# Kernel tuning notes

Hardware: AMD Instinct MI355X
Metric: run time of the kernel (lower is better)

Reference implementation:

```python
"""Hybrid decoder trunk: DEPTH post-norm (DeepNorm) layers, each
  x <- LN(alpha*x + 0.5*SwiGLU_1(x))                 (macaron half-step FFN)
  x <- LN(alpha*x + HybridMixer(x))                  (three parallel causal token mixers)
  x <- LN(alpha*x + 0.5*SwiGLU_2(x))                 (macaron half-step FFN)
HybridMixer: one combined input projection -> [A: LongNet dilated sliding-window attention |
B: sliding-window GQA with attention sinks | C: DSA indexer + top-k sparse MQA attention |
per-branch gate logits]; each branch -> D_MODEL by its own projection, merged by per-channel
sigmoid gates (Griffin-style), then one output projection.
Inputs: x (BATCH, SEQ, D_MODEL) f32, positions (BATCH, SEQ) int32, per-layer weights stacked on a
leading DEPTH axis. Output: (BATCH, SEQ, D_MODEL).
"""
import jax, jax.numpy as jnp
from jax import lax
import numpy as np

D_MODEL = 1024
BATCH = 16
SEQ = 2048
DEPTH = 4

HEAD_DIM = 64
ROPE_THETA = 10000.0
A_HEADS = 8
A_CONFIGS = ((128, 1), (512, 4), (2048, 16))
B_HEADS = 8
B_KV_HEADS = 2
B_WINDOW = 128
C_HEADS = 8
IDX_HEADS = 8
IDX_DIM = 64
TOPK_MAX = 256
QUERY_BLOCK = 128
BAND_BLOCK = 128
D_FF = 2816
LN_EPS = 1e-5
DN_ALPHA = (2 * DEPTH) ** 0.25
DN_BETA = (8 * DEPTH) ** -0.25

A_W = A_HEADS * HEAD_DIM
B_QW = B_HEADS * HEAD_DIM
B_KW = B_KV_HEADS * HEAD_DIM
C_W = C_HEADS * HEAD_DIM
IN_SIZES = (A_W, A_W, A_W,
            B_QW, B_KW, B_KW,
            C_W, HEAD_DIM, HEAD_DIM,
            IDX_HEADS * IDX_DIM, IDX_DIM, IDX_HEADS,
            D_MODEL, D_MODEL, D_MODEL)
D_IN = sum(IN_SIZES)


def layer_norm(x, g, b):
    xf = x.astype(jnp.float32)
    mu = xf.mean(-1, keepdims=True)
    var = jnp.square(xf - mu).mean(-1, keepdims=True)
    y = (xf - mu) * lax.rsqrt(var + LN_EPS)
    return (y * g.astype(jnp.float32) + b.astype(jnp.float32)).astype(x.dtype)


def rope_tables(positions, dim):
    inv = ROPE_THETA ** (-jnp.arange(0, dim, 2, dtype=jnp.float32) / dim)
    ang = positions.astype(jnp.float32)[..., None] * inv
    return jnp.cos(ang), jnp.sin(ang)


def apply_rope(t, cos, sin):
    tf = t.astype(jnp.float32)
    t1, t2 = jnp.split(tf, 2, axis=-1)
    c = cos[:, :, None, :]
    s = sin[:, :, None, :]
    return jnp.concatenate([t1 * c - t2 * s, t2 * c + t1 * s], axis=-1).astype(t.dtype)


def swiglu(x, w_in, w_out):
    gate, up = jnp.split(x @ w_in, 2, axis=-1)
    return (jax.nn.silu(gate) * up) @ w_out


def banded_attention(q, k, v, max_dist, sink=None):
    """Causal band attention in blocks of BAND_BLOCK queries, each reading its own and the previous key block.
    q: (N, L, H, Dh); k, v: (N, L, G, Dh), H = G*R (grouped heads). Query t reads keys s with
    0 <= t - s <= max_dist (max_dist <= BAND_BLOCK). Optional per-head sink logit joins the normaliser.
    Returns out (N, L, H, Dh) and log of the softmax denominator (N, L, H) in float32."""
    n, l, h, dh = q.shape
    g = k.shape[2]
    r = h // g
    blk = BAND_BLOCK
    nb = -(-l // blk)
    pad = nb * blk - l
    qp = jnp.pad(q, ((0, 0), (0, pad), (0, 0), (0, 0))).reshape(n, nb, blk, g, r, dh)

    def kv_blocks(t):
        tp = jnp.pad(t, ((0, 0), (blk, pad), (0, 0), (0, 0))).reshape(n, nb + 1, blk, g, dh)
        return jnp.concatenate([tp[:, :-1], tp[:, 1:]], axis=2)

    kb, vb = kv_blocks(k), kv_blocks(v)
    s = jnp.einsum('nbqgrd,nbkgd->nbgrqk', qp, kb, preferred_element_type=jnp.float32) * (dh ** -0.5)
    qi = jnp.arange(blk)[:, None]
    kj = jnp.arange(2 * blk)[None, :]
    dist = qi + blk - kj
    kpos = jnp.arange(nb)[:, None, None] * blk - blk + kj[None]
    valid = (dist >= 0) & (dist <= max_dist) & (kpos >= 0)
    s = jnp.where(valid[:, None, None], s, -jnp.inf)
    m = s.max(-1)
    if sink is not None:
        sk = sink.astype(jnp.float32).reshape(g, r)[:, :, None]
        m = jnp.maximum(m, sk)
    p = jnp.exp(s - m[..., None])
    den = p.sum(-1)
    if sink is not None:
        den = den + jnp.exp(sk - m)
    o = jnp.einsum('nbgrqk,nbkgd->nbqgrd', p.astype(v.dtype), vb, preferred_element_type=jnp.float32)
    o = o / den.transpose(0, 1, 4, 2, 3)[..., None]
    o = o.reshape(n, nb * blk, h, dh)[:, :l].astype(q.dtype)
    lse = (m + jnp.log(den)).transpose(0, 1, 4, 2, 3).reshape(n, nb * blk, h)[:, :l]
    return o, lse


def dilated_attention(q, k, v):
    """LongNet mixture of dilations, causal. For each (window, dilation) the query at t reads keys
    t, t-d, t-2d, ... down to t-window, gathered by stride (residue classes mod d become contiguous
    sequences, where the pattern is a band of window/d). Outputs combined per position and head with
    weights proportional to each configuration's softmax denominator.
    q, k, v: (B, S, H, Dh) with rotary applied; S divisible by every dilation."""
    b, s, h, dh = q.shape
    outs, lses = [], []
    for window, dil in A_CONFIGS:
        def fold(t):
            return t.reshape(b, s // dil, dil, h, dh).transpose(0, 2, 1, 3, 4).reshape(b * dil, s // dil, h, dh)
        o, lse = banded_attention(fold(q), fold(k), fold(v), window // dil)
        outs.append(o.reshape(b, dil, s // dil, h, dh).transpose(0, 2, 1, 3, 4).reshape(b, s, h, dh))
        lses.append(lse.reshape(b, dil, s // dil, h).transpose(0, 2, 1, 3).reshape(b, s, h))
    wts = jax.nn.softmax(jnp.stack(lses, 0), axis=0)
    o = jnp.einsum('cbsh,cbshd->bshd', wts, jnp.stack(outs, 0).astype(jnp.float32))
    return o.astype(q.dtype)


def dsa_attention(q, k, v, q_idx, k_idx, w_idx):
    """DSA: lightning indexer I[t,s] = sum_h w[t,h] relu(q_idx[t,h].k_idx[s]) over causal keys, keep the
    top k_sel keys per query, gather them and run softmax attention (MQA: keys/values shared by heads).
    q: (B, S, H, Dh); k, v: (B, S, Dh); q_idx: (B, S, Hi, Di); k_idx: (B, S, Di); w_idx: (B, S, Hi)."""
    b, s, h, dh = q.shape
    k_sel = min(TOPK_MAX, s // 4)
    nq = s // QUERY_BLOCK
    key_pos = jnp.arange(s)
    gather = jax.vmap(lambda t, ix: t[ix])

    def block(i):
        start = i * QUERY_BLOCK
        qb = lax.dynamic_slice_in_dim(q, start, QUERY_BLOCK, axis=1)
        qib = lax.dynamic_slice_in_dim(q_idx, start, QUERY_BLOCK, axis=1)
        wb = lax.dynamic_slice_in_dim(w_idx, start, QUERY_BLOCK, axis=1)
        qpos = start + jnp.arange(QUERY_BLOCK)
        causal = key_pos[None, :] <= qpos[:, None]
        dots = jnp.einsum('bqhd,bsd->bqhs', qib, k_idx, preferred_element_type=jnp.float32)
        score = jnp.einsum('bqhs,bqh->bqs', jax.nn.relu(dots), wb.astype(jnp.float32))
        score = jnp.where(causal[None], score, -jnp.inf)
        _, idx = lax.top_k(score, k_sel)
        sel_valid = idx <= qpos[None, :, None]
        kg = gather(k, idx)
        vg = gather(v, idx)
        att = jnp.einsum('bqhd,bqkd->bhqk', qb, kg, preferred_element_type=jnp.float32) * (dh ** -0.5)
        att = jnp.where(sel_valid[:, None], att, -jnp.inf)
        p = jax.nn.softmax(att, axis=-1)
        return jnp.einsum('bhqk,bqkd->bqhd', p.astype(v.dtype), vg,
                          preferred_element_type=jnp.float32).astype(q.dtype)

    out = lax.map(block, jnp.arange(nq))
    return out.transpose(1, 0, 2, 3, 4).reshape(b, s, h, dh)


def hybrid_mixer(x, cos, sin, w_in, sink_b, w_br_a, w_br_b, w_br_c, w_out):
    b, s, _ = x.shape
    proj = x @ w_in
    splits = [int(c) for c in np.cumsum(IN_SIZES)[:-1]]
    (qa, ka, va, qb, kb, vb, qc, kc, vc, qi, ki, wi, ga, gb, gc) = jnp.split(proj, splits, axis=-1)

    def heads(t, nh):
        return t.reshape(b, s, nh, -1)

    o_a = dilated_attention(apply_rope(heads(qa, A_HEADS), cos, sin),
                            apply_rope(heads(ka, A_HEADS), cos, sin),
                            heads(va, A_HEADS)).reshape(b, s, A_W)
    o_b, _ = banded_attention(apply_rope(heads(qb, B_HEADS), cos, sin),
                              apply_rope(heads(kb, B_KV_HEADS), cos, sin),
                              heads(vb, B_KV_HEADS), B_WINDOW - 1, sink_b)
    o_b = o_b.reshape(b, s, B_QW)
    o_c = dsa_attention(apply_rope(heads(qc, C_HEADS), cos, sin),
                        apply_rope(heads(kc, 1), cos, sin)[:, :, 0],
                        vc,
                        apply_rope(heads(qi, IDX_HEADS), cos, sin),
                        apply_rope(heads(ki, 1), cos, sin)[:, :, 0],
                        wi).reshape(b, s, C_W)
    merged = (jax.nn.sigmoid(ga) * (o_a @ w_br_a)
              + jax.nn.sigmoid(gb) * (o_b @ w_br_b)
              + jax.nn.sigmoid(gc) * (o_c @ w_br_c))
    return merged @ w_out


def setup_inputs(seed: int = 0) -> dict:
    key = jax.random.key(seed)
    ks = jax.random.split(key, 16)
    f32 = jnp.float32

    def nrm(k, shape, scale):
        return jax.random.normal(k, shape, f32) * scale

    x = jax.random.normal(ks[0], (BATCH, SEQ, D_MODEL), f32)
    offs = jax.random.randint(ks[1], (BATCH, 1), 0, 4096, dtype=jnp.int32)
    positions = jnp.arange(SEQ, dtype=jnp.int32)[None, :] + offs
    return {
        "x": x,
        "positions": positions,
        "w_in": nrm(ks[2], (DEPTH, D_MODEL, D_IN), D_MODEL ** -0.5),
        "sink_b": nrm(ks[3], (DEPTH, B_HEADS), 0.5),
        "w_br_a": nrm(ks[4], (DEPTH, A_W, D_MODEL), A_W ** -0.5),
        "w_br_b": nrm(ks[5], (DEPTH, B_QW, D_MODEL), B_QW ** -0.5),
        "w_br_c": nrm(ks[6], (DEPTH, C_W, D_MODEL), C_W ** -0.5),
        "w_out": nrm(ks[7], (DEPTH, D_MODEL, D_MODEL), D_MODEL ** -0.5 * DN_BETA),
        "ffn1_in": nrm(ks[8], (DEPTH, D_MODEL, 2 * D_FF), D_MODEL ** -0.5),
        "ffn1_out": nrm(ks[9], (DEPTH, D_FF, D_MODEL), D_FF ** -0.5 * DN_BETA),
        "ffn2_in": nrm(ks[10], (DEPTH, D_MODEL, 2 * D_FF), D_MODEL ** -0.5),
        "ffn2_out": nrm(ks[11], (DEPTH, D_FF, D_MODEL), D_FF ** -0.5 * DN_BETA),
        "ln_g": 1.0 + nrm(ks[12], (DEPTH, 3, D_MODEL), 0.02),
        "ln_b": nrm(ks[13], (DEPTH, 3, D_MODEL), 0.02),
    }


def reference(x, positions, w_in, sink_b, w_br_a, w_br_b, w_br_c, w_out,
              ffn1_in, ffn1_out, ffn2_in, ffn2_out, ln_g, ln_b):
    cos, sin = rope_tables(positions, HEAD_DIM)
    for l in range(DEPTH):
        x = layer_norm(DN_ALPHA * x + 0.5 * swiglu(x, ffn1_in[l], ffn1_out[l]), ln_g[l, 0], ln_b[l, 0])
        x = layer_norm(DN_ALPHA * x + hybrid_mixer(x, cos, sin, w_in[l], sink_b[l], w_br_a[l],
                                                   w_br_b[l], w_br_c[l], w_out[l]),
                       ln_g[l, 1], ln_b[l, 1])
        x = layer_norm(DN_ALPHA * x + 0.5 * swiglu(x, ffn2_in[l], ffn2_out[l]), ln_g[l, 2], ln_b[l, 2])
    return x
```

## Files before the change

### kernel.hip

```cpp
#define BAND_NQ 4
#include <hip/hip_runtime.h>
#include <hip/hip_cooperative_groups.h>
#include <cstdio>
#include <cstdint>
namespace cg = cooperative_groups;

#ifndef MK_MULTI
#define MK_MULTI 0
#endif

constexpr int T_ = 32768, D_ = 1024, FF_ = 2816, SEQ_ = 2048, NB_ = 16, DEPTH_ = 4;
constexpr int NP_ = 3584, NG_ = 3072, NO_ = 1536, DIN_ = 6600;
constexpr float LN_EPS_ = 1e-5f;
constexpr float ALPHA_ = 1.6817928305074292f;
constexpr float SC2_ = 0.125f * 1.4426950408889634f;
constexpr int PC_QA = 0, PC_KA = 512, PC_QB = 1024, PC_QC = 1536, PC_QI = 2048, PC_KB = 2560, PC_KC = 2688, PC_KI = 2752, PC_VA = 2816, PC_VB = 3328, PC_VC = 3456, PC_WI = 3520;
constexpr int SC_QA = 0, SC_KA = 512, SC_VA = 1024, SC_QB = 1536, SC_KB = 2048, SC_VB = 2176, SC_QC = 2304, SC_KC = 2816, SC_VC = 2880, SC_QI = 2944, SC_KI = 3456, SC_WI = 3520, SC_G = 3528;

constexpr size_t MiB = 1u << 20;
constexpr size_t WS_STATS = 0;
constexpr size_t WS_ROPE  = 8 * MiB;
constexpr size_t WS_LNV   = 16 * MiB;
constexpr size_t WS_AUX   = WS_LNV + 8192;
constexpr int AUX_G1 = 0, AUX_B1 = 5632, AUX_G3 = 11264, AUX_B3 = 14848, AUX_G4 = 18432, AUX_B4 = 21504, AUX_G7 = 24576, AUX_B7 = 30208, AUX_END = 35840;
constexpr size_t WS_LSE   = 17 * MiB;
constexpr size_t WS_YB    = 20 * MiB;
constexpr size_t WS_W     = 84 * MiB;
constexpr size_t WE_1 = 0, WE_2 = WE_1 + (size_t)5632 * 1024, WE_3 = WE_2 + (size_t)1024 * 2816, WE_4 = WE_3 + (size_t)3584 * 1024, WE_5 = WE_4 + (size_t)3072 * 1024,
                 WE_6 = WE_5 + (size_t)3072 * 512, WE_7 = WE_6 + (size_t)1024 * 1024, WE_8 = WE_7 + (size_t)5632 * 1024, WE_END = WE_8 + (size_t)1024 * 2816;
static_assert(WE_END * 2 <= 52 * MiB, "weights");
constexpr size_t WS_BIG   = 136 * MiB;
constexpr size_t WS_OBUF  = 360 * MiB;
constexpr size_t WS_ACX   = 456 * MiB;
constexpr size_t WS_END   = 520 * MiB;
static_assert(WS_AUX + AUX_END * 4 <= WS_LSE && WS_LSE + 3 * MiB <= WS_YB && WS_BIG + (size_t)T_ * NP_ * 2 <= WS_OBUF, "ws map");

#define LAS __attribute__((address_space(3)))
typedef unsigned short bf16_t;
typedef short bf16x8 __attribute__((ext_vector_type(8)));
typedef short s16x4 __attribute__((ext_vector_type(4)));
typedef float f32x4 __attribute__((ext_vector_type(4)));
typedef float f32x2 __attribute__((ext_vector_type(2)));
typedef unsigned u32x4 __attribute__((ext_vector_type(4)));
typedef unsigned u32x2 __attribute__((ext_vector_type(2)));
__device__ __forceinline__ unsigned f2bf(float f) { unsigned u = __float_as_uint(f); return (u + 0x7fffu + ((u >> 16) & 1u)) >> 16; }
__device__ __forceinline__ float bf2f(unsigned v) { return __uint_as_float(v << 16); }
typedef __bf16 bf16x2_t __attribute__((ext_vector_type(2)));
__device__ __forceinline__ unsigned cvt_pk_bf16(float lo, float hi) { const f32x2 v = {lo, hi}; const bf16x2_t b = __builtin_convertvector(v, bf16x2_t); return __builtin_bit_cast(unsigned, b); }
__device__ __forceinline__ float fast_exp2(float x) { return __builtin_amdgcn_exp2f(x); }
__device__ __forceinline__ float fast_rcp(float x) { return __builtin_amdgcn_rcpf(x); }
__device__ __forceinline__ float xmax16(float v) { const auto r = __builtin_amdgcn_permlane16_swap(__float_as_uint(v), __float_as_uint(v), false, false); return fmaxf(__uint_as_float(r[0]), __uint_as_float(r[1])); }
__device__ __forceinline__ float xmax32(float v) { const auto r = __builtin_amdgcn_permlane32_swap(__float_as_uint(v), __float_as_uint(v), false, false); return fmaxf(__uint_as_float(r[0]), __uint_as_float(r[1])); }
__device__ __forceinline__ float xsum16(float v) { const auto r = __builtin_amdgcn_permlane16_swap(__float_as_uint(v), __float_as_uint(v), false, false); return __uint_as_float(r[0]) + __uint_as_float(r[1]); }
__device__ __forceinline__ float xsum32(float v) { const auto r = __builtin_amdgcn_permlane32_swap(__float_as_uint(v), __float_as_uint(v), false, false); return __uint_as_float(r[0]) + __uint_as_float(r[1]); }
__device__ __forceinline__ float sigmoid_f(float x) { return fast_rcp(1.0f + fast_exp2(-1.4426950408889634f * x)); }
__device__ __forceinline__ void row_stats(const float* st, int row, int fq, float& mu, float& rstd) {
    const f32x4* p = (const f32x4*)(st + (size_t)row * 32 + fq * 8);
    const f32x4 a = p[0], b = p[1];
    float s1 = (a[0] + a[2]) + (b[0] + b[2]), s2 = (a[1] + a[3]) + (b[1] + b[3]);
    s1 = xsum32(xsum16(s1)); s2 = xsum32(xsum16(s2));
    mu = s1 * (1.0f / 1024.0f); const float var = fmaxf(s2 * (1.0f / 1024.0f) - mu * mu, 0.f); rstd = rsqrtf(var + LN_EPS_);
}

namespace pg8 {
#define PG8_LAS __attribute__((address_space(3)))
constexpr int BM = 256, BK = 64, HALF = 128, HTB = HALF * BK * 2, STAGE_BYTES = 8 * HTB, NXCD = 8, WGM = 8;
__host__ __device__ __forceinline__ int lds_byte(int r, int c) { const int st = (r >> 4) * 2 + (c >> 5), rr = r & 15, cc = c & 31, ob = rr * 64 + cc * 2; return st * 1024 + (ob ^ (((ob >> 9) & 1) << 5)); }
__host__ __device__ __forceinline__ void stage_rc(int b, int& R, int& C) { const int st = b / 1024, sb = b % 1024, swz = sb ^ (((sb >> 9) & 1) << 5); R = (st >> 1) * 16 + swz / 64; C = (st & 1) * 32 + (swz % 64) / 2; }
__host__ __device__ __forceinline__ int perm32(int rho) { const int n = rho >> 4, i = rho & 15; return 8 * (i >> 2) + 4 * n + (i & 3); }
struct Unit { int pm, pn, ac; };
struct Gemm { const bf16_t* A; const bf16_t* Bt; int lda, K; };
struct StaticOrder {
    int nM, nN, nwg, G, c;
    __device__ void init(int M, int N, int G_, int c_) { nM = M / BM; nN = N / BM; nwg = nM * nN; G = G_; c = c_; }
    __device__ bool next(int i, Unit& u) const {
        const long L = (long)i * G + c; if (L >= nwg) return false;
        int wgid = (int)L; { const int q = nwg / NXCD, r = nwg % NXCD, xcd = wgid % NXCD, off = wgid / NXCD; wgid = (xcd < r ? xcd * (q + 1) : r * (q + 1) + (xcd - r) * q) + off; }
        const int nig = WGM * nN, gid = wgid / nig, fm = gid * WGM, gsz = (nM - fm) < WGM ? (nM - fm) : WGM;
        u.pm = fm + ((wgid % nig) % gsz); u.pn = (wgid % nig) / gsz; u.ac = 0; return true;
    }
    __device__ __forceinline__ void a_ready(const Unit&) const {}
    __device__ __forceinline__ void done(const Unit&) const {}
};
struct BranchOrder {
    StaticOrder so;
    __device__ void init(int G_, int c_) { so.init(T_, 1024, G_, c_); }
    __device__ bool next(int i, Unit& u) const { const int br = i % 3; if (!so.next(i / 3, u)) return false; u.pn += 4 * br; u.ac = br * 512 * 2; return true; }
    __device__ __forceinline__ void a_ready(const Unit&) const {}
    __device__ __forceinline__ void done(const Unit&) const {}
};
template <class Epi, class Sched, bool ALIGN_EPI = false, bool SP2 = false>
__device__ __forceinline__ void gemm_phase(PG8_LAS unsigned char* lds, const Gemm g, const Sched& S, const Epi& E) {
    int tid_ = threadIdx.x; asm volatile("" : "+v"(tid_));
    const int tid = tid_, wid = __builtin_amdgcn_readfirstlane(tid >> 6), lane = tid & 63, wr = wid >> 2, wc = wid & 3, fr = lane & 15, fq = lane >> 4;
    const int K = g.K, nt = K / BK, LDA = g.lda;
    unsigned voffA[2], voffB[2];
#pragma unroll
    for (int i = 0; i < 2; ++i) { int R, C; stage_rc(tid * 16 + i * 8192, R, C); const int Rb = Epi::PERM ? ((R & ~31) + perm32(R & 31)) : R;
        voffA[i] = (unsigned)(R * LDA + C) * 2u; voffB[i] = (unsigned)(Rb * K + C) * 2u; }
    const size_t kstep = (size_t)(BK * 2);
    const size_t hstepB = (size_t)HALF * K * 2, hstepA = (size_t)HALF * LDA * 2;
    const size_t tstepA = 2 * hstepA, tstepB = 2 * hstepB;
    const unsigned ldsw = (unsigned)wid * 1024u;
    const int aoff = lds_byte(wr * 64 + fr, fq * 8), boff = lds_byte(wc * 32 + fr, fq * 8);
#define PG8_SA(b, h) (((b) * 2 + (h)) * HTB)
#define PG8_SB(b, h) ((4 + (b) * 2 + (h)) * HTB)
#define PG8_STAGE(bufoff, gbase, voff) do { _Pragma("unroll") for (int _i = 0; _i < 2; ++_i) \
        __builtin_amdgcn_global_load_lds((const unsigned*)((const char*)(gbase) + (voff)[_i]), (PG8_LAS unsigned*)(lds + (bufoff) + ldsw + _i * 8192), 16, 0, 0); } while (0)
#define PG8_LDA(dst, b, h) do { _Pragma("unroll") for (int m = 0; m < 4; ++m) _Pragma("unroll") for (int k = 0; k < 2; ++k) dst[m][k] = *(const PG8_LAS bf16x8*)(lds + PG8_SA(b, h) + aoff + m * 2048 + k * 1024); } while (0)
#define PG8_LDB(dst, b, h) do { _Pragma("unroll") for (int n = 0; n < 2; ++n) _Pragma("unroll") for (int k = 0; k < 2; ++k) dst[n][k] = *(const PG8_LAS bf16x8*)(lds + PG8_SB(b, h) + boff + n * 2048 + k * 1024); } while (0)
#define PG8_MMA(ai, bj, At, Bt) do { __builtin_amdgcn_s_setprio(1); _Pragma("unroll") for (int m = 0; m < 4; ++m) _Pragma("unroll") for (int n = 0; n < 2; ++n) _Pragma("unroll") for (int k = 0; k < 2; ++k) \
        acc[ai][bj][m][n] = __builtin_amdgcn_mfma_f32_16x16x32_bf16(Bt[n][k], At[m][k], acc[ai][bj][m][n], 0, 0, 0); __builtin_amdgcn_s_setprio(0); } while (0)
#define PG8_WAIT_V(n) asm volatile("s_waitcnt vmcnt(" #n ")" ::: "memory")
#define PG8_WAIT_L(n) asm volatile("s_waitcnt lgkmcnt(" #n ")" ::: "memory")
#define PG8_BAR __builtin_amdgcn_s_barrier()
#define PG8_SCHED __builtin_amdgcn_sched_barrier(0)
    Unit cur, nxt; int ui = 0;
    if (!S.next(0, cur)) return;
    f32x4 acc[2][2][4][2];
#pragma unroll
    for (int a = 0; a < 2; ++a)
#pragma unroll
        for (int b = 0; b < 2; ++b)
#pragma unroll
            for (int m = 0; m < 4; ++m)
#pragma unroll
                for (int n = 0; n < 2; ++n) acc[a][b][m][n] = (f32x4){0.f, 0.f, 0.f, 0.f};
    bf16x8 At[4][2], B0[2][2], B1[2][2];
    const char* cA = (const char*)g.A + (size_t)cur.pm * tstepA + cur.ac; const char* cB = (const char*)g.Bt + (size_t)cur.pn * tstepB;
    S.a_ready(cur);
    if constexpr (SP2) {
        PG8_STAGE(PG8_SB(0, 0), cB, voffB); PG8_STAGE(PG8_SB(0, 1), cB + hstepB, voffB); PG8_STAGE(PG8_SA(0, 0), cA, voffA); PG8_STAGE(PG8_SA(0, 1), cA + hstepA, voffA);
        if (wr == 1) PG8_BAR;
        PG8_WAIT_V(2); PG8_BAR;
        PG8_STAGE(PG8_SB(1, 0), cB + kstep, voffB); PG8_STAGE(PG8_SA(1, 0), cA + kstep, voffA); PG8_STAGE(PG8_SB(1, 1), cB + hstepB + kstep, voffB);
        PG8_WAIT_V(6); PG8_BAR;
    } else {
        PG8_STAGE(PG8_SB(0, 0), cB, voffB); PG8_STAGE(PG8_SA(0, 0), cA, voffA); PG8_STAGE(PG8_SB(0, 1), cB + hstepB, voffB); PG8_STAGE(PG8_SA(0, 1), cA + hstepA, voffA);
        if (wr == 1) PG8_BAR;
        PG8_WAIT_V(4); PG8_BAR;
        PG8_STAGE(PG8_SB(1, 0), cB + kstep, voffB); PG8_STAGE(PG8_SA(1, 0), cA + kstep, voffA); PG8_STAGE(PG8_SB(1, 1), cB + hstepB + kstep, voffB);
        PG8_WAIT_V(6); PG8_BAR;
    }
    for (;;) {
        const bool has_next = S.next(ui + 1, nxt);
        const char* nA = has_next ? (const char*)g.A + (size_t)nxt.pm * tstepA + nxt.ac : cA; const char* nB = has_next ? (const char*)g.Bt + (size_t)nxt.pn * tstepB : cB;
        for (int t = 0; t < nt; t += 2) {
            if constexpr (Epi::MIDK) { if (t == 8 || t == 16) E.mid(acc, cur, t, wr, wc, fr, fq); }
            const bool last = (t == nt - 2);
            const char* a1 = cA + (size_t)(t + 1) * kstep;
            const char* a2 = last ? nA : cA + (size_t)(t + 2) * kstep; const char* b2 = last ? nB : cB + (size_t)(t + 2) * kstep;
            const char* a3 = a2 + kstep; const char* b3 = b2 + kstep;
            if (last && has_next) S.a_ready(nxt);
            if constexpr (SP2) {
            PG8_LDB(B0, 0, 0); PG8_LDB(B1, 0, 1); PG8_SCHED; PG8_LDA(At, 0, 0); PG8_STAGE(PG8_SA(1, 1), a1 + hstepA, voffA);
            PG8_WAIT_V(8); PG8_WAIT_L(0); PG8_BAR; PG8_MMA(0, 0, At, B0); PG8_MMA(0, 1, At, B1); PG8_BAR; PG8_SCHED;
            PG8_LDA(At, 0, 1); PG8_STAGE(PG8_SB(0, 0), b2, voffB); PG8_STAGE(PG8_SB(0, 1), b2 + hstepB, voffB); PG8_STAGE(PG8_SA(0, 0), a2, voffA);
            PG8_WAIT_V(8); PG8_WAIT_L(0); PG8_BAR; PG8_MMA(1, 0, At, B0); PG8_MMA(1, 1, At, B1); PG8_BAR; PG8_SCHED;
            PG8_LDB(B0, 1, 0); PG8_LDB(B1, 1, 1); PG8_SCHED; PG8_LDA(At, 1, 0); PG8_STAGE(PG8_SA(0, 1), a2 + hstepA, voffA);
            PG8_WAIT_V(8); PG8_WAIT_L(0); PG8_BAR; PG8_MMA(0, 0, At, B0); PG8_MMA(0, 1, At, B1); PG8_BAR; PG8_SCHED;
            PG8_LDA(At, 1, 1); PG8_STAGE(PG8_SB(1, 0), b3, voffB); PG8_STAGE(PG8_SB(1, 1), b3 + hstepB, voffB); PG8_STAGE(PG8_SA(1, 0), a3, voffA);
            PG8_WAIT_V(8); PG8_WAIT_L(0); PG8_BAR; PG8_MMA(1, 0, At, B0); PG8_MMA(1, 1, At, B1); PG8_BAR; PG8_SCHED;
            } else {
            PG8_LDB(B0, 0, 0); PG8_SCHED; PG8_LDA(At, 0, 0); PG8_STAGE(PG8_SA(1, 1), a1 + hstepA, voffA);
            PG8_WAIT_L(8); PG8_BAR; PG8_WAIT_L(0); PG8_MMA(0, 0, At, B0); PG8_BAR; PG8_SCHED;
            PG8_LDB(B1, 0, 1); PG8_STAGE(PG8_SB(0, 0), b2, voffB);
            PG8_BAR; PG8_WAIT_L(0); PG8_MMA(0, 1, At, B1); PG8_BAR;
            PG8_LDA(At, 0, 1); PG8_STAGE(PG8_SA(0, 0), a2, voffA);
            PG8_BAR; PG8_WAIT_L(0); PG8_MMA(1, 0, At, B0); PG8_BAR; PG8_SCHED;
            PG8_STAGE(PG8_SB(0, 1), b2 + hstepB, voffB);
            PG8_WAIT_V(6); PG8_BAR; PG8_MMA(1, 1, At, B1); PG8_BAR;
            PG8_LDB(B0, 1, 0); PG8_SCHED; PG8_LDA(At, 1, 0); PG8_STAGE(PG8_SA(0, 1), a2 + hstepA, voffA);
            PG8_WAIT_L(8); PG8_BAR; PG8_WAIT_L(0); PG8_MMA(0, 0, At, B0); PG8_BAR; PG8_SCHED;
            PG8_LDB(B1, 1, 1); PG8_STAGE(PG8_SB(1, 0), b3, voffB);
            PG8_BAR; PG8_WAIT_L(0); PG8_MMA(0, 1, At, B1); PG8_BAR;
            PG8_LDA(At, 1, 1); PG8_STAGE(PG8_SA(1, 0), a3, voffA);
            PG8_BAR; PG8_WAIT_L(0); PG8_MMA(1, 0, At, B0); PG8_BAR; PG8_SCHED;
            PG8_STAGE(PG8_SB(1, 1), b3 + hstepB, voffB);
            PG8_WAIT_V(6); PG8_BAR; PG8_MMA(1, 1, At, B1); PG8_BAR;
            }
        }
        if constexpr (ALIGN_EPI) { if (wr == 0) PG8_BAR; }
        if constexpr (!Epi::AFTER_DRAIN) { E(acc, cur, wr, wc, fr, fq); S.done(cur); }
        if (!has_next) break;
#pragma unroll
        for (int a = 0; a < 2; ++a)
#pragma unroll
            for (int b = 0; b < 2; ++b)
#pragma unroll
                for (int m = 0; m < 4; ++m)
#pragma unroll
                    for (int n = 0; n < 2; ++n) acc[a][b][m][n] = (f32x4){0.f, 0.f, 0.f, 0.f};
        cur = nxt; cA = nA; cB = nB; ++ui;
        if constexpr (ALIGN_EPI) { if (wr == 1) PG8_BAR; }
    }
    PG8_WAIT_V(0);
    if constexpr (!ALIGN_EPI) { if (wr == 0) PG8_BAR; }
    PG8_BAR;
    if constexpr (Epi::AFTER_DRAIN) { E.fused(acc, cur, wr, wc, fr, fq, lds, wid, lane); S.done(cur); }
#undef PG8_SA
#undef PG8_SB
#undef PG8_STAGE
#undef PG8_LDA
#undef PG8_LDB
#undef PG8_MMA
#undef PG8_WAIT_V
#undef PG8_WAIT_L
#undef PG8_BAR
#undef PG8_SCHED
}
}

__device__ __forceinline__ u32x4 pack8(const f32x4 a, const f32x4 b) { u32x4 w; w.x = cvt_pk_bf16(a[0], a[1]); w.y = cvt_pk_bf16(a[2], a[3]); w.z = cvt_pk_bf16(b[0], b[1]); w.w = cvt_pk_bf16(b[2], b[3]); return w; }
__device__ __forceinline__ void unpack8(const u32x4 w, f32x4& a, f32x4& b) {
    a[0] = __uint_as_float(w.x << 16); a[1] = __uint_as_float(w.x & 0xffff0000u); a[2] = __uint_as_float(w.y << 16); a[3] = __uint_as_float(w.y & 0xffff0000u);
    b[0] = __uint_as_float(w.z << 16); b[1] = __uint_as_float(w.z & 0xffff0000u); b[2] = __uint_as_float(w.w << 16); b[3] = __uint_as_float(w.w & 0xffff0000u); }
__device__ __forceinline__ f32x4 silu_mul(const f32x4 g, const f32x4 u) { f32x4 r;
#pragma unroll
    for (int e = 0; e < 4; ++e) r[e] = g[e] * sigmoid_f(g[e]) * u[e];
    return r; }

__device__ __forceinline__ void row_stats4(const float* st, int rowb, int fq, float (&mu)[4], float (&rs)[4]) {
    f32x4 a[4], b[4];
#pragma unroll
    for (int m = 0; m < 4; ++m) { const f32x4* p = (const f32x4*)(st + (size_t)(rowb + m * 16) * 32 + fq * 8); a[m] = p[0]; b[m] = p[1]; }
#pragma unroll
    for (int m = 0; m < 4; ++m) { float s1 = (a[m][0] + a[m][2]) + (b[m][0] + b[m][2]), s2 = (a[m][1] + a[m][3]) + (b[m][1] + b[m][3]);
        s1 = xsum32(xsum16(s1)); s2 = xsum32(xsum16(s2));
        const float mm = s1 * (1.0f / 1024.0f); mu[m] = mm; rs[m] = rsqrtf(fmaxf(s2 * (1.0f / 1024.0f) - mm * mm, 0.f) + LN_EPS_); }
    asm volatile("" ::: "memory");
}
struct EpiSwiglu {
    static constexpr bool PERM = true, AFTER_DRAIN = false, MIDK = false;
    bf16_t* H; const float* st; const float* gW; const float* bW;
    __device__ __forceinline__ void operator()(const f32x4 (&acc)[2][2][4][2], const pg8::Unit& u, int wr, int wc, int fr, int fq) const {
        const int row0 = u.pm * 256 + wr * 64 + fr, cl = wc * 32 + fq * 8, cB0 = u.pn * 256 + cl;
#pragma unroll
        for (int ai = 0; ai < 2; ++ai) { float mu4[4], rs4[4]; row_stats4(st, row0 + ai * 128, fq, mu4, rs4);
#pragma unroll
            for (int m = 0; m < 4; ++m) { const int row = row0 + ai * 128 + m * 16; const float mu = mu4[m], rs = rs4[m];
                f32x4 g0[2], g1[2], b0[2], b1[2];
#pragma unroll
                for (int n = 0; n < 2; ++n) { g0[n] = *(const f32x4*)(gW + cB0 + 4 * n); g1[n] = *(const f32x4*)(gW + cB0 + 128 + 4 * n); b0[n] = *(const f32x4*)(bW + cB0 + 4 * n); b1[n] = *(const f32x4*)(bW + cB0 + 128 + 4 * n); }
                f32x4 h[2];
#pragma unroll
                for (int n = 0; n < 2; ++n) { const f32x4 zg = (acc[ai][0][m][n] - g0[n] * mu) * rs + b0[n], zu = (acc[ai][1][m][n] - g1[n] * mu) * rs + b1[n]; h[n] = silu_mul(zg, zu); }
                *(u32x4*)(H + (size_t)row * FF_ + u.pn * 128 + cl) = pack8(h[0], h[1]); asm volatile("" ::: "memory"); } }
    }
};
struct EpiResid {
    static constexpr bool PERM = true, AFTER_DRAIN = false, MIDK = false;
    const float* Yin; float* Y; bf16_t* Yb; const float* stp; float* stn; const float* g; const float* b; float sc;
    __device__ __forceinline__ void operator()(const f32x4 (&acc)[2][2][4][2], const pg8::Unit& u, int wr, int wc, int fr, int fq) const {
        const int row0 = u.pm * 256 + wr * 64 + fr, col0 = u.pn * 256 + wc * 32 + fq * 8;
#pragma unroll
        for (int ai = 0; ai < 2; ++ai) { float mu4[4], rs4[4]; row_stats4(stp, row0 + ai * 128, fq, mu4, rs4);
#pragma unroll
            for (int m = 0; m < 4; ++m) { const int row = row0 + ai * 128 + m * 16; const float mu = mu4[m], rs = rs4[m];
                float s1 = 0.f, s2 = 0.f;
#pragma unroll
                for (int bj = 0; bj < 2; ++bj) { float* yp = Y + (size_t)row * D_ + col0 + bj * 128; const float* yi = Yin + (size_t)row * D_ + col0 + bj * 128; f32x4 v[2];
#pragma unroll
                    for (int n = 0; n < 2; ++n) { const f32x4 yo = *(const f32x4*)(yi + 4 * n), gvv = *(const f32x4*)(g + col0 + bj * 128 + 4 * n), bvv = *(const f32x4*)(b + col0 + bj * 128 + 4 * n); v[n] = (((yo - mu) * rs) * gvv + bvv) * ALPHA_ + acc[ai][bj][m][n] * sc;
                        *(f32x4*)(yp + 4 * n) = v[n]; s1 += (v[n][0] + v[n][1]) + (v[n][2] + v[n][3]); s2 += (v[n][0] * v[n][0] + v[n][1] * v[n][1]) + (v[n][2] * v[n][2] + v[n][3] * v[n][3]); }
                    *(u32x4*)(Yb + (size_t)row * D_ + col0 + bj * 128) = pack8(v[0], v[1]); }
                s1 = xsum32(xsum16(s1)); s2 = xsum32(xsum16(s2));
                if (fq == 0) *(f32x2*)(stn + (size_t)row * 32 + (u.pn * 4 + wc) * 2) = (f32x2){s1, s2}; asm volatile("" ::: "memory"); } }
    }
};
struct EpiProj {
    static constexpr bool PERM = true, AFTER_DRAIN = false, MIDK = false;
    bf16_t* P; const float* st; const float* gW; const float* bW; const float* cosT; const float* sinT;
    __device__ __forceinline__ void operator()(const f32x4 (&acc)[2][2][4][2], const pg8::Unit& u, int wr, int wc, int fr, int fq) const {
        const int row0 = u.pm * 256 + wr * 64 + fr, cl = wc * 32 + fq * 8, cB0 = u.pn * 256 + cl;
        const bool rope = u.pn < 11, qsc = (u.pn < 2) || (u.pn >= 4 && u.pn < 8);
#pragma unroll
        for (int ai = 0; ai < 2; ++ai) { float mu4[4], rs4[4]; row_stats4(st, row0 + ai * 128, fq, mu4, rs4);
#pragma unroll
          for (int mh = 0; mh < 2; ++mh) { f32x4 cv[2][2], sv[2][2];
            if (rope) {
#pragma unroll
                for (int mm = 0; mm < 2; ++mm)
#pragma unroll
                    for (int n = 0; n < 2; ++n) { const size_t ro = (size_t)(row0 + ai * 128 + (2 * mh + mm) * 16) * 32 + fq * 8 + 4 * n; cv[mm][n] = *(const f32x4*)(cosT + ro); sv[mm][n] = *(const f32x4*)(sinT + ro); } }
#pragma unroll
            for (int mm = 0; mm < 2; ++mm) { const int m = 2 * mh + mm; const int row = row0 + ai * 128 + m * 16; const float mu = mu4[m], rs = rs4[m];
                f32x4 g0[2], g1[2], b0[2], b1[2];
#pragma unroll
                for (int n = 0; n < 2; ++n) { g0[n] = *(const f32x4*)(gW + cB0 + 4 * n); g1[n] = *(const f32x4*)(gW + cB0 + 128 + 4 * n); b0[n] = *(const f32x4*)(bW + cB0 + 4 * n); b1[n] = *(const f32x4*)(bW + cB0 + 128 + 4 * n); }
                f32x4 t1[2], t2[2];
#pragma unroll
                for (int n = 0; n < 2; ++n) { t1[n] = (acc[ai][0][m][n] - g0[n] * mu) * rs + b0[n]; t2[n] = (acc[ai][1][m][n] - g1[n] * mu) * rs + b1[n]; }
                bf16_t* pr = P + (size_t)row * NP_ + u.pn * 256;
                if (rope) { f32x4 o1[2], o2[2];
#pragma unroll
                    for (int n = 0; n < 2; ++n) { const f32x4 c = cv[mm][n], s = sv[mm][n];
                        o1[n] = t1[n] * c - t2[n] * s; o2[n] = t2[n] * c + t1[n] * s; }
                    if (qsc) { o1[0] *= SC2_; o1[1] *= SC2_; o2[0] *= SC2_; o2[1] *= SC2_; }
                    *(u32x4*)(pr + wc * 64 + fq * 8) = pack8(o1[0], o1[1]); *(u32x4*)(pr + wc * 64 + 32 + fq * 8) = pack8(o2[0], o2[1]);
                } else { *(u32x4*)(pr + cl) = pack8(t1[0], t1[1]); *(u32x4*)(pr + 128 + cl) = pack8(t2[0], t2[1]); } asm volatile("" ::: "memory"); } } }
    }
};
struct EpiGate {
    static constexpr bool PERM = true, AFTER_DRAIN = false, MIDK = false;
    bf16_t* G; const float* st; const float* gW; const float* bW;
    __device__ __forceinline__ void operator()(const f32x4 (&acc)[2][2][4][2], const pg8::Unit& u, int wr, int wc, int fr, int fq) const {
        const int row0 = u.pm * 256 + wr * 64 + fr, cl = wc * 32 + fq * 8, cB0 = u.pn * 256 + cl;
#pragma unroll
        for (int ai = 0; ai < 2; ++ai) { float mu4[4], rs4[4]; row_stats4(st, row0 + ai * 128, fq, mu4, rs4);
#pragma unroll
            for (int m = 0; m < 4; ++m) { const int row = row0 + ai * 128 + m * 16; const float mu = mu4[m], rs = rs4[m];
#pragma unroll
                for (int bj = 0; bj < 2; ++bj) { f32x4 z[2];
#pragma unroll
                    for (int n = 0; n < 2; ++n) { z[n] = (acc[ai][bj][m][n] - *(const f32x4*)(gW + cB0 + bj * 128 + 4 * n) * mu) * rs + *(const f32x4*)(bW + cB0 + bj * 128 + 4 * n);
#pragma unroll
                        for (int e = 0; e < 4; ++e) z[n][e] = sigmoid_f(z[n][e]); }
                    *(u32x4*)(G + (size_t)row * NG_ + cB0 + bj * 128) = pack8(z[0], z[1]); } asm volatile("" ::: "memory"); } }
    }
};
struct EpiBranch {
    static constexpr bool PERM = true, AFTER_DRAIN = false, MIDK = true;
    const bf16_t* G; bf16_t* Mg;
    __device__ __forceinline__ void mid(f32x4 (&acc)[2][2][4][2], const pg8::Unit& u, int t, int wr, int wc, int fr, int fq) const {
        const int brd = (t >> 3) - 1;
        int fr_ = fr; asm volatile("" : "+v"(fr_));
        const int row0 = u.pm * 256 + wr * 64 + fr_, col0 = u.pn * 256 + wc * 32 + fq * 8;
#pragma unroll
        for (int ai = 0; ai < 2; ++ai)
#pragma unroll
            for (int m = 0; m < 4; ++m) { const bf16_t* gp = G + (size_t)(row0 + ai * 128 + m * 16) * NG_ + brd * 1024 + col0;
#pragma unroll
                for (int bj = 0; bj < 2; ++bj)
#pragma unroll
                    for (int n = 0; n < 2; ++n) { const u32x2 x = *(const u32x2*)(gp + bj * 128 + 4 * n), y = *(const u32x2*)(gp + 1024 + bj * 128 + 4 * n);
                        acc[ai][bj][m][n][0] *= __uint_as_float(x.x << 16) * fast_rcp(fmaxf(__uint_as_float(y.x << 16), 1e-30f)); acc[ai][bj][m][n][1] *= __uint_as_float(x.x & 0xffff0000u) * fast_rcp(fmaxf(__uint_as_float(y.x & 0xffff0000u), 1e-30f));
                        acc[ai][bj][m][n][2] *= __uint_as_float(x.y << 16) * fast_rcp(fmaxf(__uint_as_float(y.y << 16), 1e-30f)); acc[ai][bj][m][n][3] *= __uint_as_float(x.y & 0xffff0000u) * fast_rcp(fmaxf(__uint_as_float(y.y & 0xffff0000u), 1e-30f));
                        asm volatile("" ::: "memory"); } }
    }
    __device__ __forceinline__ void operator()(const f32x4 (&acc)[2][2][4][2], const pg8::Unit& u, int wr, int wc, int fr, int fq) const {
        const int row0 = u.pm * 256 + wr * 64 + fr, col0 = u.pn * 256 + wc * 32 + fq * 8;
#pragma unroll
        for (int ai = 0; ai < 2; ++ai)
#pragma unroll
            for (int m = 0; m < 4; ++m) { const int row = row0 + ai * 128 + m * 16;
#pragma unroll
                for (int bj = 0; bj < 2; ++bj) { f32x4 ga, gb; unpack8(*(const u32x4*)(G + (size_t)row * NG_ + 2048 + col0 + bj * 128), ga, gb);
                    *(u32x4*)(Mg + (size_t)row * D_ + col0 + bj * 128) = pack8(ga * acc[ai][bj][m][0], gb * acc[ai][bj][m][1]); }
                asm volatile("" ::: "memory"); }
    }
};

#ifndef DSA1_REPS
#define DSA1_REPS 1
#endif
#ifndef DSA3_REPS
#define DSA3_REPS 1
#endif
#define MFMA16(a, b, c) __builtin_amdgcn_mfma_f32_16x16x32_bf16((a), (b), (c), 0, 0, 0)
typedef short v4i16_t __attribute__((ext_vector_type(4)));
__device__ __forceinline__ s16x4 tr_read(LAS unsigned char* p) { return __builtin_bit_cast(s16x4, __builtin_amdgcn_ds_read_tr16_b64_v4i16((LAS v4i16_t*)p)); }
struct KVRegs { bf16x8 ka[2], kb[2]; u32x4 v[4]; };
__device__ __forceinline__ void kv_load(KVRegs& r, const bf16_t* kbase, size_t kst, const bf16_t* vbase, int s, int lane) {
    const int li = lane & 15, g4 = lane >> 4;
    const bf16_t* k0 = kbase + (size_t)(32 * s + li) * kst + 8 * g4;
    r.ka[0] = *(const bf16x8*)k0; r.ka[1] = *(const bf16x8*)(k0 + 32);
    const bf16_t* k1 = k0 + 16 * kst;
    r.kb[0] = *(const bf16x8*)k1; r.kb[1] = *(const bf16x8*)(k1 + 32);
    const bf16_t* vp = vbase + (size_t)(32 * s + (lane >> 1)) * kst + (lane & 1) * 32;
#pragma unroll
    for (int i = 0; i < 4; ++i) r.v[i] = *(const u32x4*)(vp + 8 * i);
}
struct BandMask { int k0, iq, W; __device__ __forceinline__ float operator()(int ko, float s) const { return ((unsigned)(iq - (k0 + ko)) <= (unsigned)W) ? s : -INFINITY; } };
struct SelMask { unsigned w; __device__ __forceinline__ float operator()(int ko, float s) const { const int mk = (int)(w << (31 - ko)) >> 31; return __uint_as_float((__float_as_uint(s) & (unsigned)mk) | (0xff800000u & ~(unsigned)mk)); } };
template <class MaskF>
__device__ __forceinline__ void attn_step(const KVRegs& r, const bf16x8 (&bq)[2], LAS unsigned char* vl, int lane, const MaskF mask, float& m, float& l, f32x4 (&o)[4]) {
    const int g4 = lane >> 4;
    { LAS unsigned char* wp = vl + (lane >> 1) * 128 + (lane & 1) * 64;
#pragma unroll
      for (int i = 0; i < 4; ++i) *(LAS u32x4*)(wp + 16 * i) = r.v[i]; }
    f32x4 sa = (f32x4){0.f, 0.f, 0.f, 0.f}, sb = (f32x4){0.f, 0.f, 0.f, 0.f};
    sa = MFMA16(r.ka[0], bq[0], sa); sa = MFMA16(r.ka[1], bq[1], sa);
    sb = MFMA16(r.kb[0], bq[0], sb); sb = MFMA16(r.kb[1], bq[1], sb);
    float x[8];
#pragma unroll
    for (int e = 0; e < 4; ++e) { x[e] = mask(4 * g4 + e, sa[e]); x[4 + e] = mask(16 + 4 * g4 + e, sb[e]); }
    float tm = fmaxf(fmaxf(fmaxf(x[0], x[1]), fmaxf(x[2], x[3])), fmaxf(fmaxf(x[4], x[5]), fmaxf(x[6], x[7])));
    tm = xmax32(xmax16(tm));
    const float mn = fmaxf(m, tm);
    if (__ballot(mn > m)) { const float al = fast_exp2(m - mn); l *= al;
#pragma unroll
        for (int db = 0; db < 4; ++db) o[db] = o[db] * al; }
    m = mn;
    float p[8], ps = 0.f;
#pragma unroll
    for (int e = 0; e < 8; ++e) { p[e] = fast_exp2(x[e] - mn); ps += p[e]; }
    l += ps;
    u32x4 pw; pw.x = cvt_pk_bf16(p[0], p[1]); pw.y = cvt_pk_bf16(p[2], p[3]); pw.z = cvt_pk_bf16(p[4], p[5]); pw.w = cvt_pk_bf16(p[6], p[7]);
    const bf16x8 pf = __builtin_bit_cast(bf16x8, pw);
    asm volatile("s_waitcnt lgkmcnt(0)" ::: "memory");
    LAS unsigned char* rd = vl + (4 * g4 + ((lane & 15) >> 2)) * 128 + (lane & 3) * 8;
#pragma unroll
    for (int db = 0; db < 4; ++db) { const s16x4 t0 = tr_read(rd + db * 32), t1 = tr_read(rd + 16 * 128 + db * 32);
        const bf16x8 vf = (bf16x8){t0[0], t0[1], t0[2], t0[3], t1[0], t1[1], t1[2], t1[3]};
        o[db] = MFMA16(vf, pf, o[db]); }
    asm volatile("s_waitcnt lgkmcnt(0)" ::: "memory");
}
__device__ __forceinline__ void attn_store(const f32x4 (&o)[4], float inv, bf16_t* op, int g4) {
#pragma unroll
    for (int db = 0; db < 4; ++db) { u32x2 w; w.x = cvt_pk_bf16(o[db][0] * inv, o[db][1] * inv); w.y = cvt_pk_bf16(o[db][2] * inv, o[db][3] * inv); *(u32x2*)(op + 16 * db + 4 * g4) = w; }
}
struct BandGen { int iq, W; __device__ __forceinline__ BandMask operator()(int s) const { return BandMask{32 * s, iq, W}; } };
struct SelGen { const LAS unsigned char* row; __device__ __forceinline__ SelMask operator()(int s) const { return SelMask{*(const LAS unsigned*)(row + 4 * s)}; } };
template <class Gen>
__device__ __forceinline__ void attn_loop(const bf16_t* kbase, size_t kst, const bf16_t* vbase, int s_lo, int s_hi, const bf16x8 (&bq)[2], LAS unsigned char* vl, int lane, const Gen gen, float& m, float& l, f32x4 (&o)[4]) {
    KVRegs kv[4];
    kv_load(kv[0], kbase, kst, vbase, s_lo, lane);
    if (s_lo + 1 <= s_hi) kv_load(kv[1], kbase, kst, vbase, s_lo + 1, lane);
    if (s_lo + 2 <= s_hi) kv_load(kv[2], kbase, kst, vbase, s_lo + 2, lane);
    for (int s = s_lo; s <= s_hi; s += 4) {
#pragma unroll
        for (int j = 0; j < 4; ++j) {
            if (s + j <= s_hi) {
                if (s + j + 3 <= s_hi) kv_load(kv[(j + 3) & 3], kbase, kst, vbase, s + j + 3, lane);
                attn_step(kv[j], bq, vl, lane, gen(s + j), m, l, o);
            }
        }
    }
}
template <int NQ>
__device__ __forceinline__ void band_step(const KVRegs& r, const bf16x8 (&bq)[NQ][2], LAS unsigned char* vl, int lane, int s, int q0, int W, float (&m)[NQ], float (&l)[NQ], f32x4 (&o)[NQ][4]) {
    const int g4 = lane >> 4, qi = lane & 15;
    { LAS unsigned char* wp = vl + (lane >> 1) * 128 + (lane & 1) * 64;
#pragma unroll
      for (int i = 0; i < 4; ++i) *(LAS u32x4*)(wp + 16 * i) = r.v[i]; }
    asm volatile("s_waitcnt lgkmcnt(0)" ::: "memory");
    bf16x8 vf[4];
    { LAS unsigned char* rd = vl + (4 * g4 + (qi >> 2)) * 128 + (lane & 3) * 8;
#pragma unroll
      for (int db = 0; db < 4; ++db) { const s16x4 t0 = tr_read(rd + db * 32), t1 = tr_read(rd + 16 * 128 + db * 32);
          vf[db] = (bf16x8){t0[0], t0[1], t0[2], t0[3], t1[0], t1[1], t1[2], t1[3]}; } }
#pragma unroll
    for (int g = 0; g < NQ; ++g) {
        const int qlo = q0 + 16 * g;
        if (32 * s <= qlo + 15 && 32 * s + 31 >= qlo - W) {
            f32x4 sa = (f32x4){0.f, 0.f, 0.f, 0.f}, sb = (f32x4){0.f, 0.f, 0.f, 0.f};
            sa = MFMA16(r.ka[0], bq[g][0], sa); sa = MFMA16(r.ka[1], bq[g][1], sa);
            sb = MFMA16(r.kb[0], bq[g][0], sb); sb = MFMA16(r.kb[1], bq[g][1], sb);
            const BandMask mask{32 * s, qlo + qi, W};
            float x[8];
#pragma unroll
            for (int e = 0; e < 4; ++e) { x[e] = mask(4 * g4 + e, sa[e]); x[4 + e] = mask(16 + 4 * g4 + e, sb[e]); }
            float tm = fmaxf(fmaxf(fmaxf(x[0], x[1]), fmaxf(x[2], x[3])), fmaxf(fmaxf(x[4], x[5]), fmaxf(x[6], x[7])));
            tm = xmax32(xmax16(tm));
            const float mn = fmaxf(m[g], tm);
            if (__ballot(mn > m[g])) { const float al = fast_exp2(m[g] - mn); l[g] *= al;
#pragma unroll
                for (int db = 0; db < 4; ++db) o[g][db] = o[g][db] * al; }
            m[g] = mn;
            float pp[8], ps = 0.f;
#pragma unroll
            for (int e = 0; e < 8; ++e) { pp[e] = fast_exp2(x[e] - mn); ps += pp[e]; }
            l[g] += ps;
            u32x4 pw; pw.x = cvt_pk_bf16(pp[0], pp[1]); pw.y = cvt_pk_bf16(pp[2], pp[3]); pw.z = cvt_pk_bf16(pp[4], pp[5]); pw.w = cvt_pk_bf16(pp[6], pp[7]);
            const bf16x8 pf = __builtin_bit_cast(bf16x8, pw);
#pragma unroll
            for (int db = 0; db < 4; ++db) o[g][db] = MFMA16(vf[db], pf, o[g][db]);
        }
    }
}
template <int NQ>
__device__ __forceinline__ void band_unit(int u, const bf16_t* P, bf16_t* OB, bf16_t* ACX, float* LSE, const float* sink, LAS unsigned char* vl, int lane_in) {
    int lane = lane_in; asm volatile("" : "+v"(lane));
    constexpr int UQ = 16 * NQ, TPS = SEQ_ / UQ, UPC = NB_ * 8 * TPS;
    static_assert(UPC == 4096, "unit order below assumes 64-query units");
    const int q_ = u >> 11, cfg = q_ & 3, rr = (u & 2047) + 2048 * (q_ >> 2), b = rr / (8 * TPS), h = (rr / TPS) & 7, ts = rr % TPS;
    const int d = (cfg == 1) ? 4 : (cfg == 2) ? 16 : 1, tpc = TPS / d, cls = ts / tpc, it = ts % tpc, q0 = UQ * it, W = (cfg == 3) ? 127 : 128;
    const int qcol = (cfg < 3) ? PC_QA + h * 64 : PC_QB + h * 64, kcol = (cfg < 3) ? PC_KA + h * 64 : PC_KB + (h >> 2) * 64, vcol = (cfg < 3) ? PC_VA + h * 64 : PC_VB + (h >> 2) * 64;
    const size_t rowbase = (size_t)b * SEQ_ + cls, kst = (size_t)d * NP_;
    const bf16_t* kbase = P + rowbase * NP_ + kcol; const bf16_t* vbase = P + rowbase * NP_ + vcol;
    const int qi = lane & 15, g4 = lane >> 4;
    bf16x8 bq[NQ][2]; float m[NQ], l[NQ]; f32x4 o[NQ][4];
#pragma unroll
    for (int g = 0; g < NQ; ++g) { const bf16_t* qp = P + (rowbase + (size_t)d * (q0 + 16 * g + qi)) * NP_ + qcol + 8 * g4; bq[g][0] = *(const bf16x8*)qp; bq[g][1] = *(const bf16x8*)(qp + 32);
        m[g] = -1e30f; l[g] = 0.f; if (cfg == 3) { m[g] = sink[h] * 1.4426950408889634f; l[g] = (g4 == 0) ? 1.f : 0.f; }
#pragma unroll
        for (int db = 0; db < 4; ++db) o[g][db] = (f32x4){0.f, 0.f, 0.f, 0.f}; }
    const int s_hi = (q0 + UQ - 1) >> 5, s_lo = (q0 >= 128) ? ((q0 - 128) >> 5) : 0;
    constexpr int RING = (NQ > 2) ? 2 : 3;
    KVRegs kv[RING];
    kv_load(kv[0], kbase, kst, vbase, s_lo, lane);
    if (RING > 2 && s_lo + 1 <= s_hi) kv_load(kv[1], kbase, kst, vbase, s_lo + 1, lane);
    for (int s = s_lo; s <= s_hi; s += RING) {
#pragma unroll
        for (int j = 0; j < RING; ++j) {
            if (s + j <= s_hi) {
                if (s + j + RING - 1 <= s_hi) kv_load(kv[(j + RING - 1) % RING], kbase, kst, vbase, s + j + RING - 1, lane);
                band_step<NQ>(kv[j], bq, vl, lane, s + j, q0, W, m, l, o);
            }
        }
    }
#pragma unroll
    for (int g = 0; g < NQ; ++g) {
        const size_t tq = rowbase + (size_t)d * (q0 + 16 * g + qi);
        float lt = l[g]; lt = xsum32(xsum16(lt));
        bf16_t* op = (cfg == 0) ? OB + tq * NO_ + h * 64 : (cfg == 3) ? OB + tq * NO_ + 512 + h * 64 : ACX + (size_t)(cfg - 1) * T_ * 512 + tq * 512 + h * 64;
        attn_store(o[g], fast_rcp(lt), op, g4);
        if (cfg < 3 && g4 == 0) LSE[(size_t)cfg * T_ * 8 + tq * 8 + h] = m[g] + __log2f(lt);
    }
}
template <class MaskF>
__device__ __forceinline__ void attn_step_lds(const LAS unsigned char* kl, LAS unsigned char* vl, const bf16x8 (&bq)[2], int lane, const MaskF mask, float& m, float& l, f32x4 (&o)[4]) {
    const int g4 = lane >> 4, li = lane & 15;
    const LAS unsigned char* kp = kl + li * 144 + 16 * g4;
    const bf16x8 ka0 = *(const LAS bf16x8*)kp, ka1 = *(const LAS bf16x8*)(kp + 64), kb0 = *(const LAS bf16x8*)(kp + 16 * 144), kb1 = *(const LAS bf16x8*)(kp + 16 * 144 + 64);
    f32x4 sa = (f32x4){0.f, 0.f, 0.f, 0.f}, sb = (f32x4){0.f, 0.f, 0.f, 0.f};
    sa = MFMA16(ka0, bq[0], sa); sa = MFMA16(ka1, bq[1], sa);
    sb = MFMA16(kb0, bq[0], sb); sb = MFMA16(kb1, bq[1], sb);
    LAS unsigned char* rd = vl + (4 * g4 + (li >> 2)) * 128 + (lane & 3) * 8;
    s16x4 t0[4], t1[4];
#pragma unroll
    for (int db = 0; db < 4; ++db) { t0[db] = tr_read(rd + db * 32); t1[db] = tr_read(rd + 16 * 128 + db * 32); }
    float x[8];
#pragma unroll
    for (int e = 0; e < 4; ++e) { x[e] = mask(4 * g4 + e, sa[e]); x[4 + e] = mask(16 + 4 * g4 + e, sb[e]); }
    float tm = fmaxf(fmaxf(fmaxf(x[0], x[1]), fmaxf(x[2], x[3])), fmaxf(fmaxf(x[4], x[5]), fmaxf(x[6], x[7])));
    tm = xmax32(xmax16(tm));
    const float mn = fmaxf(m, tm);
    if (__ballot(mn > m)) { const float al = fast_exp2(m - mn); l *= al;
#pragma unroll
        for (int db = 0; db < 4; ++db) o[db] = o[db] * al; }
    m = mn;
    float p[8], ps = 0.f;
#pragma unroll
    for (int e = 0; e < 8; ++e) { p[e] = fast_exp2(x[e] - mn); ps += p[e]; }
    l += ps;
    u32x4 pw; pw.x = cvt_pk_bf16(p[0], p[1]); pw.y = cvt_pk_bf16(p[2], p[3]); pw.z = cvt_pk_bf16(p[4], p[5]); pw.w = cvt_pk_bf16(p[6], p[7]);
    const bf16x8 pf = __builtin_bit_cast(bf16x8, pw);
#pragma unroll
    for (int db = 0; db < 4; ++db) { const bf16x8 vf = (bf16x8){t0[db][0], t0[db][1], t0[db][2], t0[db][3], t1[db][0], t1[db][1], t1[db][2], t1[db][3]};
        o[db] = MFMA16(vf, pf, o[db]); }
}
constexpr int C_SCW = 4112, C_IDX = 16 * C_SCW, C_CNT = C_IDX + 16 * 512, C_VT = C_CNT + 64, C_VST = 0, C_LDS_END = C_VT + 8 * 4096;
__device__ __forceinline__ unsigned f16key(unsigned h) { return (h & 0x8000u) ? (~h & 0xffffu) : (h | 0x8000u); }
__device__ __forceinline__ unsigned wave_sum_u32(unsigned c) {
    c += (unsigned)__builtin_amdgcn_update_dpp(0, (int)c, 0x128, 0xf, 0xf, false);
    c += (unsigned)__builtin_amdgcn_update_dpp(0, (int)c, 0x124, 0xf, 0xf, false);
    c += (unsigned)__builtin_amdgcn_update_dpp(0, (int)c, 0x122, 0xf, 0xf, false);
    c += (unsigned)__builtin_amdgcn_update_dpp(0, (int)c, 0x121, 0xf, 0xf, false);
    { const auto r = __builtin_amdgcn_permlane16_swap(c, c, false, false); c = r[0] + r[1]; }
    { const auto r = __builtin_amdgcn_permlane32_swap(c, c, false, false); c = r[0] + r[1]; }
    return c;
}
template <int NJ>
__device__ __forceinline__ void dsa_select(LAS unsigned char* lds, int qs, int t, int lane) {
    unsigned v[NJ];
#pragma unroll
    for (int j = 0; j < NJ; ++j) { const int key = 64 * j + lane; const unsigned raw = *(const LAS unsigned short*)(lds + qs * C_SCW + key * 2); v[j] = (key <= t) ? f16key(raw) : 0u; }
    unsigned theta = 1u; int need = t + 1;
    if (t + 1 > 256) {
        need = 256; theta = 0u;
        for (int bit = 15; bit >= 0; --bit) { const unsigned tr = theta | (1u << bit); unsigned c = 0u;
#pragma unroll
            for (int j = 0; j < NJ; ++j) c += (v[j] >= tr) ? 1u : 0u;
            c = wave_sum_u32(c);
            theta = (c >= 256u) ? tr : theta; }
        theta = (unsigned)__builtin_amdgcn_readfirstlane((int)theta);
    }
    int cgt = 0;
#pragma unroll
    for (int j = 0; j < NJ; ++j) cgt += __popcll(__ballot(v[j] > theta));
    const int rem = need - cgt; int taken = 0, base = 0;
    LAS unsigned short* il = (LAS unsigned short*)(lds + C_IDX + qs * 512);
#pragma unroll
    for (int j = 0; j < NJ; ++j) {
        const bool eq = (v[j] == theta);
        const unsigned long long tmask = __ballot(eq);
        const int rank = (int)__builtin_amdgcn_mbcnt_hi((unsigned)(tmask >> 32), __builtin_amdgcn_mbcnt_lo((unsigned)tmask, 0u)) + taken;
        const bool sel = (v[j] > theta) || (eq && rank < rem);
        const unsigned long long smask = __ballot(sel);
        taken += __popcll(tmask);
        const int pos = base + (int)__builtin_amdgcn_mbcnt_hi((unsigned)(smask >> 32), __builtin_amdgcn_mbcnt_lo((unsigned)smask, 0u));
        if (sel) il[pos] = (unsigned short)(64 * j + lane);
        base += __popcll(smask);
    }
#pragma unroll
    for (int i = 0; i < 4; ++i) { const int pos = base + lane + 64 * i; if (pos < 256) il[pos] = 0; }
    if (lane == 0) *(LAS int*)(lds + C_CNT + qs * 4) = base;
}
struct CountMask { int s32, cnt; __device__ __forceinline__ float operator()(int ko, float s) const { return (s32 + ko < cnt) ? s : -INFINITY; } };
__device__ __forceinline__ void kv_gather(KVRegs& r, const bf16_t* Pb, const LAS unsigned short* il, int s, int lane) {
    const int li = lane & 15, g4 = lane >> 4;
    const unsigned ra = il[32 * s + li], rb = il[32 * s + 16 + li], rv = il[32 * s + (lane >> 1)];
    const bf16_t* k0 = Pb + (size_t)ra * NP_ + PC_KC + 8 * g4; const bf16_t* k1 = Pb + (size_t)rb * NP_ + PC_KC + 8 * g4;
    r.ka[0] = *(const bf16x8*)k0; r.ka[1] = *(const bf16x8*)(k0 + 32); r.kb[0] = *(const bf16x8*)k1; r.kb[1] = *(const bf16x8*)(k1 + 32);
    const bf16_t* vp = Pb + (size_t)rv * NP_ + PC_VC + (lane & 1) * 32;
#pragma unroll
    for (int i = 0; i < 4; ++i) r.v[i] = *(const u32x4*)(vp + 8 * i);
}
__device__ __forceinline__ void dsa_unit(int b, int blk, const bf16_t* P, bf16_t* OB, LAS unsigned char* lds, int wave, int tid_in) {
    int tid = tid_in; asm volatile("" : "+v"(tid));
    const int lane = tid & 63;
    const int t0 = blk * 16, nk = t0 + 16; const size_t tok0 = (size_t)b * SEQ_;
    const int qi = lane & 15, g4 = lane >> 4;
    const bf16_t* qrow = P + (tok0 + t0 + qi) * NP_;
    {
        bf16x8 bqi[8][2]; float w[8];
#pragma unroll
        for (int h = 0; h < 8; ++h) { bqi[h][0] = *(const bf16x8*)(qrow + PC_QI + h * 64 + 8 * g4); bqi[h][1] = *(const bf16x8*)(qrow + PC_QI + h * 64 + 32 + 8 * g4); }
        { const u32x4 ww = *(const u32x4*)(qrow + PC_WI); f32x4 wa, wb; unpack8(ww, wa, wb);
#pragma unroll
          for (int e = 0; e < 4; ++e) { w[e] = wa[e]; w[4 + e] = wb[e]; } }
        const int ntile = nk >> 4;
        const bf16_t* kp0 = P + (tok0 + qi) * NP_ + PC_KI + 8 * g4;
        bf16x8 kf[6][2];
#pragma unroll
        for (int i = 0; i < 5; ++i) if (wave + 8 * i < ntile) { const bf16_t* kp = kp0 + (size_t)(16 * (wave + 8 * i)) * NP_; kf[i][0] = *(const bf16x8*)kp; kf[i][1] = *(const bf16x8*)(kp + 32); }
        for (int kt = wave; kt < ntile; kt += 48) {
#pragma unroll
            for (int j = 0; j < 6; ++j) {
                const int kc = kt + 8 * j;
                if (kc < ntile) {
                    if (kc + 40 < ntile) { const bf16_t* kp = kp0 + (size_t)(16 * (kc + 40)) * NP_; kf[(j + 5) % 6][0] = *(const bf16x8*)kp; kf[(j + 5) % 6][1] = *(const bf16x8*)(kp + 32); }
                    f32x4 sc = (f32x4){0.f, 0.f, 0.f, 0.f};
#pragma unroll
                    for (int h = 0; h < 8; ++h) { f32x4 s = (f32x4){0.f, 0.f, 0.f, 0.f}; s = MFMA16(kf[j][0], bqi[h][0], s); s = MFMA16(kf[j][1], bqi[h][1], s);
#pragma unroll
                        for (int e = 0; e < 4; ++e) sc[e] = fmaf(w[h], fmaxf(s[e], 0.f), sc[e]); }
                    u32x2 o2;
                    { const _Float16 h0 = (_Float16)sc[0], h1 = (_Float16)sc[1], h2 = (_Float16)sc[2], h3 = (_Float16)sc[3];
                      o2.x = (unsigned)__builtin_bit_cast(unsigned short, h0) | ((unsigned)__builtin_bit_cast(unsigned short, h1) << 16);
                      o2.y = (unsigned)__builtin_bit_cast(unsigned short, h2) | ((unsigned)__builtin_bit_cast(unsigned short, h3) << 16); }
                    *(LAS u32x2*)(lds + qi * C_SCW + (16 * kc + 4 * g4) * 2) = o2;
                }
            }
        }
    }
    __syncthreads();
    {
        const int nj = (nk + 63) >> 6;
        for (int qq = 0; qq < 2; ++qq) {
            const int qs = wave * 2 + qq, t = t0 + qs;
            if (nj <= 8) dsa_select<8>(lds, qs, t, lane); else if (nj <= 16) dsa_select<16>(lds, qs, t, lane); else if (nj <= 24) dsa_select<24>(lds, qs, t, lane); else dsa_select<32>(lds, qs, t, lane);
        }
    }
    __syncthreads();
    {
        const bf16_t* Pb = P + tok0 * NP_;
        LAS unsigned char* vl = lds + C_VT + wave * 4096;
        const int col = lane & 15;
        for (int qq = 0; qq < 2; ++qq) {
            const int qs = wave * 2 + qq;
            const LAS unsigned short* il = (const LAS unsigned short*)(lds + C_IDX + qs * 512);
            const int cnt = *(const LAS int*)(lds + C_CNT + qs * 4);
            bf16x8 bq[2];
            { const bf16_t* qp = P + (tok0 + t0 + qs) * NP_ + PC_QC + (col & 7) * 64 + 8 * g4; bq[0] = *(const bf16x8*)qp; bq[1] = *(const bf16x8*)(qp + 32);
              if (col >= 8) { bq[0] = (bf16x8){0, 0, 0, 0, 0, 0, 0, 0}; bq[1] = bq[0]; } }
            float m = -1e30f, l = 0.f; f32x4 o[4];
#pragma unroll
            for (int db = 0; db < 4; ++db) o[db] = (f32x4){0.f, 0.f, 0.f, 0.f};
            const int s_hi = ((cnt + 31) >> 5) - 1;
            KVRegs kv[2];
            kv_gather(kv[0], Pb, il, 0, lane);
            for (int s = 0; s <= s_hi; s += 2) {
#pragma unroll
                for (int j = 0; j < 2; ++j) {
                    if (s + j <= s_hi) {
                        if (s + j + 1 <= s_hi) kv_gather(kv[(j + 1) % 2], Pb, il, s + j + 1, lane);
                        attn_step(kv[j], bq, vl, lane, CountMask{32 * (s + j), cnt}, m, l, o);
                    }
                }
            }
            float lt = l; lt = xsum32(xsum16(lt));
            if (col < 8) attn_store(o, fast_rcp(lt), OB + (tok0 + t0 + qs) * NO_ + 1024 + col * 64, g4);
        }
    }
    __syncthreads();
}

__device__ __forceinline__ void prep_load(f32x4 (&r)[8], const float* W, int N_src, int k0, int src_col, bool cv, int lane) {
    const float* p = W + (size_t)(k0 + (lane >> 3)) * N_src + src_col + 4 * (lane & 7);
#pragma unroll
    for (int i = 0; i < 8; ++i) r[i] = cv ? *(const f32x4*)(p + (size_t)(8 * i) * N_src) : (f32x4){0.f, 0.f, 0.f, 0.f};
}
__device__ __forceinline__ void prep_chunk(const f32x4 (&r)[8], int k0, int ldd, const float* g, const float* b, bf16_t* dst, LAS float* scr, int lane, f32x4& sg, f32x4& sb) {
    const int c4 = lane & 7, r8 = lane >> 3;
#pragma unroll
    for (int i = 0; i < 8; ++i) { const int row = r8 + 8 * i; const float gv = g ? g[k0 + row] : 1.f, bv = b ? b[k0 + row] : 0.f; f32x4 wr;
#pragma unroll
        for (int e = 0; e < 4; ++e) { wr[e] = bf2f(f2bf(r[i][e] * gv)); scr[row * 33 + 4 * c4 + e] = wr[e]; }
        sg += wr; sb += r[i] * bv; }
    asm volatile("s_waitcnt lgkmcnt(0)" ::: "memory");
    const int c = lane & 7;
#pragma unroll
    for (int j = 0; j < 4; ++j) { const int nn = (lane >> 3) + 8 * j; const LAS float* s = scr + (8 * c) * 33 + nn;
        u32x4 o; o.x = (f2bf(s[0]) | (f2bf(s[33]) << 16)); o.y = (f2bf(s[66]) | (f2bf(s[99]) << 16)); o.z = (f2bf(s[132]) | (f2bf(s[165]) << 16)); o.w = (f2bf(s[198]) | (f2bf(s[231]) << 16));
        *(u32x4*)(dst + (size_t)nn * ldd + k0 + 8 * c) = o; }
    asm volatile("s_waitcnt lgkmcnt(0)" ::: "memory");
}
__device__ __forceinline__ void prep_item(const float* W, int N_src, int ldd, int kbeg, int kend, int src_col, int nvalid, const float* g, const float* b, bf16_t* dst, float* gWo, float* bWo, LAS float* scr, int lane_in) {
    int lane = lane_in; asm volatile("" : "+v"(lane));
    const bool cv = 4 * (lane & 7) < nvalid;
    f32x4 sg = (f32x4){0.f, 0.f, 0.f, 0.f}, sb = (f32x4){0.f, 0.f, 0.f, 0.f};
    f32x4 ra[8], rb[8];
    prep_load(ra, W, N_src, kbeg, src_col, cv, lane);
    for (int k0 = kbeg; k0 < kend; k0 += 128) {
        if (k0 + 64 < kend) prep_load(rb, W, N_src, k0 + 64, src_col, cv, lane);
        prep_chunk(ra, k0, ldd, g, b, dst, scr, lane, sg, sb);
        if (k0 + 64 < kend) {
            if (k0 + 128 < kend) prep_load(ra, W, N_src, k0 + 128, src_col, cv, lane);
            prep_chunk(rb, k0 + 64, ldd, g, b, dst, scr, lane, sg, sb);
        }
    }
    if (gWo) {
#pragma unroll
        for (int e = 0; e < 4; ++e) { sg[e] += __shfl_xor(sg[e], 8); sg[e] += __shfl_xor(sg[e], 16); sg[e] += __shfl_xor(sg[e], 32); sb[e] += __shfl_xor(sb[e], 8); sb[e] += __shfl_xor(sb[e], 16); sb[e] += __shfl_xor(sb[e], 32); }
        if (lane < 8) { *(f32x4*)(gWo + 4 * lane) = sg; *(f32x4*)(bWo + 4 * lane) = sb; }
    }
}
__device__ __forceinline__ int proj_src(int G, int& nvalid) {
    const int pn = G >> 3, gi = G & 7; nvalid = 32;
    if (pn < 11) { const int bj = gi >> 2, wc = gi & 3; int hb;
        if (pn < 2) hb = SC_QA + (4 * pn + wc) * 64; else if (pn < 4) hb = SC_KA + (4 * (pn - 2) + wc) * 64; else if (pn < 6) hb = SC_QB + (4 * (pn - 4) + wc) * 64;
        else if (pn < 8) hb = SC_QC + (4 * (pn - 6) + wc) * 64; else if (pn < 10) hb = SC_QI + (4 * (pn - 8) + wc) * 64;
        else hb = (wc == 0) ? SC_KB : (wc == 1) ? SC_KB + 64 : (wc == 2) ? SC_KC : SC_KI;
        return hb + 32 * bj; }
    if (pn < 13) return SC_VA + (pn - 11) * 256 + 32 * gi;
    if (gi < 4) return SC_VB + 32 * gi;
    if (gi < 6) return SC_VC + 32 * (gi - 4);
    if (gi == 6) { nvalid = 8; return SC_WI; }
    nvalid = 0; return 0;
}
constexpr int PREP_ITEMS = 176 + 128 + 112 + 96 + 96 + 32 + 176 + 128;
struct Ptrs {
    const float *x, *w_in, *sink, *w_out, *f1i, *f1o, *f2i, *f2o, *lng, *lnb; const int* pos;
    float *Y, *stats, *cosT, *sinT, *ones, *zeros, *aux, *LSE; bf16_t *Yb, *Wb, *BIG, *OB, *ACX;
};
__device__ __forceinline__ void prep_layer(const Ptrs& p, const float* const* inp, int l, LAS unsigned char* lds, int gw, int ngw, int wave, int lane) {
    LAS float* scr = (LAS float*)(lds + wave * 8448);
    const float* g_prev = (l == 0) ? nullptr : p.lng + (size_t)((l - 1) * 3 + 2) * D_; const float* b_prev = (l == 0) ? nullptr : p.lnb + (size_t)((l - 1) * 3 + 2) * D_;
    const float* g0 = p.lng + (size_t)(l * 3 + 0) * D_; const float* b0 = p.lnb + (size_t)(l * 3 + 0) * D_;
    const float* g1 = p.lng + (size_t)(l * 3 + 1) * D_; const float* b1 = p.lnb + (size_t)(l * 3 + 1) * D_;
    for (int it = gw; it < PREP_ITEMS; it += ngw) {
        int r = it;
        const float* W; int N_src, K, kbeg = 0, kend, src, nv = 32; const float* g = nullptr; const float* b = nullptr; bf16_t* dst; float* gWo = nullptr; float* bWo = nullptr;
        if (r < 176) { const int j = r >> 3, gi = r & 7; src = (gi < 4) ? 128 * j + 32 * gi : FF_ + 128 * j + 32 * (gi - 4);
            W = p.f1i + (size_t)l * D_ * 2 * FF_; N_src = 2 * FF_; K = D_; kend = D_; g = g_prev; b = b_prev; dst = p.Wb + WE_1 + (size_t)r * 32 * D_; gWo = p.aux + AUX_G1 + r * 32; bWo = p.aux + AUX_B1 + r * 32; }
        else if ((r -= 176) < 128) { const int rg = r >> 2, kq = r & 3; W = p.f1o + (size_t)l * FF_ * D_; N_src = D_; K = FF_; kbeg = 704 * kq; kend = kbeg + 704; src = 32 * rg; dst = p.Wb + WE_2 + (size_t)rg * 32 * FF_; }
        else if ((r -= 128) < 112) { src = proj_src(r, nv); W = p.w_in + (size_t)l * D_ * DIN_; N_src = DIN_; K = D_; kend = D_; g = g0; b = b0; dst = p.Wb + WE_3 + (size_t)r * 32 * D_; gWo = p.aux + AUX_G3 + r * 32; bWo = p.aux + AUX_B3 + r * 32; }
        else if ((r -= 112) < 96) { src = SC_G + 32 * r; W = p.w_in + (size_t)l * D_ * DIN_; N_src = DIN_; K = D_; kend = D_; g = g0; b = b0; dst = p.Wb + WE_4 + (size_t)r * 32 * D_; gWo = p.aux + AUX_G4 + r * 32; bWo = p.aux + AUX_B4 + r * 32; }
        else if ((r -= 96) < 96) { const int br = r >> 5; W = inp[4 + br] + (size_t)l * 512 * D_; N_src = D_; K = 1536; kend = 512; src = 32 * (r & 31); dst = p.Wb + WE_5 + (size_t)(32 * (r & 31)) * 1536 + br * 512; }
        else if ((r -= 96) < 32) { W = p.w_out + (size_t)l * D_ * D_; N_src = D_; K = D_; kend = D_; src = 32 * r; dst = p.Wb + WE_6 + (size_t)r * 32 * D_; }
        else if ((r -= 32) < 176) { const int j = r >> 3, gi = r & 7; src = (gi < 4) ? 128 * j + 32 * gi : FF_ + 128 * j + 32 * (gi - 4);
            W = p.f2i + (size_t)l * D_ * 2 * FF_; N_src = 2 * FF_; K = D_; kend = D_; g = g1; b = b1; dst = p.Wb + WE_7 + (size_t)r * 32 * D_; gWo = p.aux + AUX_G7 + r * 32; bWo = p.aux + AUX_B7 + r * 32; }
        else { r -= 176; const int rg = r >> 2, kq = r & 3; W = p.f2o + (size_t)l * FF_ * D_; N_src = D_; K = FF_; kbeg = 704 * kq; kend = kbeg + 704; src = 32 * rg; dst = p.Wb + WE_8 + (size_t)rg * 32 * FF_; }
        prep_item(W, N_src, K, kbeg, kend, src, nv, g, b, dst, gWo, bWo, scr, lane);
    }
}
__device__ const double ROPE_INV[32] = {1.0, 0.7498942093324559, 0.5623413251903491, 0.4216965034285822, 0.31622776601683794, 0.23713737056616552, 0.1778279410038923, 0.1333521432163324, 0.1, 0.07498942093324558, 0.05623413251903491, 0.042169650342858224, 0.03162277660168379, 0.023713737056616554, 0.01778279410038923, 0.01333521432163324, 0.01, 0.007498942093324558, 0.005623413251903491, 0.004216965034285823, 0.0031622776601683794, 0.0023713737056616554, 0.0017782794100389228, 0.001333521432163324, 0.001, 0.0007498942093324559, 0.0005623413251903491, 0.00042169650342858224, 0.00031622776601683794, 0.00023713737056616554, 0.00017782794100389227, 0.0001333521432163324};
__device__ __forceinline__ double rope_inv(int i) { return ROPE_INV[i]; }
__device__ __forceinline__ void prologue(const Ptrs& p, int gtid, int ngt) {
    for (size_t c = gtid; c < (size_t)T_ * D_ / 8; c += ngt) { const f32x4 a = *(const f32x4*)(p.x + c * 8), b = *(const f32x4*)(p.x + c * 8 + 4);
        *(u32x4*)(p.Yb + c * 8) = pack8(a, b); }
    for (size_t c = gtid; c < (size_t)T_ * 8; c += ngt) { f32x4 v = (f32x4){0.f, 0.f, 0.f, 0.f}; if ((c & 7) == 0) v[1] = 1024.0f * (1.0f - LN_EPS_); *(f32x4*)(p.stats + (size_t)T_ * 32 + c * 4) = v; }
    for (size_t c = gtid; c < (size_t)T_ * 32; c += ngt) { const int t = (int)(c >> 5), i = (int)(c & 31); const double ang = (double)p.pos[t] * rope_inv(i);
        const double rev = ang * 0.15915494309189535; const double fr = rev - rint(rev); const float r = (float)(fr * 6.283185307179586);
        p.cosT[c] = __cosf(r); p.sinT[c] = __sinf(r); }
    for (int c = gtid; c < D_; c += ngt) { p.ones[c] = 1.f; p.zeros[c] = 0.f; }
}
__device__ __forceinline__ void combine_a(const Ptrs& p, int gtid, int ngt) {
    for (size_t c = gtid; c < (size_t)T_ * 64; c += ngt) { const size_t t = c >> 6; const int j = (int)(c & 63), h = j >> 3;
        const float L0 = p.LSE[t * 8 + h], L1 = p.LSE[(size_t)T_ * 8 + t * 8 + h], L2 = p.LSE[(size_t)2 * T_ * 8 + t * 8 + h];
        const float mx = fmaxf(L0, fmaxf(L1, L2)); float w0 = fast_exp2(L0 - mx), w1 = fast_exp2(L1 - mx), w2 = fast_exp2(L2 - mx); const float inv = fast_rcp(w0 + w1 + w2); w0 *= inv; w1 *= inv; w2 *= inv;
        bf16_t* o0 = p.OB + t * NO_ + j * 8; const bf16_t* o1 = p.ACX + t * 512 + j * 8; const bf16_t* o2 = p.ACX + (size_t)T_ * 512 + t * 512 + j * 8;
        f32x4 a0, b0, a1, b1, a2, b2; unpack8(*(const u32x4*)o0, a0, b0); unpack8(*(const u32x4*)o1, a1, b1); unpack8(*(const u32x4*)o2, a2, b2);
        *(u32x4*)o0 = pack8(a0 * w0 + a1 * w1 + a2 * w2, b0 * w0 + b1 * w1 + b2 * w2); }
}
__device__ __forceinline__ void final_ln(const Ptrs& p, const float* st, const float* g, const float* b, int gw, int ngw, int lane) {
    for (int row = gw; row < T_; row += ngw) { float mu, rs; row_stats(st, row, lane >> 4, mu, rs);
#pragma unroll
        for (int j = 0; j < 4; ++j) { float* yp = p.Y + (size_t)row * D_ + 256 * j + 4 * lane; const f32x4 v = *(const f32x4*)yp, gg = *(const f32x4*)(g + 256 * j + 4 * lane), bb = *(const f32x4*)(b + 256 * j + 4 * lane);
            *(f32x4*)yp = ((v - mu) * rs) * gg + bb; } }
}


typedef unsigned short bf16;
#define XB_TMO      128
#define XB_XCNT(j)  (256  + 64 * (j))
#define XB_XSUB(j)  (1280 + 64 * (j))
#define XB_XGEN(j)  (2304 + 64 * (j))
#define XB_TOP      3328
#define XB_TOPGEN   3392
#define XCD_BAR_WORDS 3456
#define XB_SPIN_CAP (1u << 18)

__device__ __forceinline__ unsigned xb_ld(unsigned* p)              { return __hip_atomic_load(p, __ATOMIC_RELAXED, __HIP_MEMORY_SCOPE_AGENT); }
__device__ __forceinline__ unsigned xb_add(unsigned* p, unsigned v) { return __hip_atomic_fetch_add(p, v, __ATOMIC_RELAXED, __HIP_MEMORY_SCOPE_AGENT); }
__device__ __forceinline__ unsigned xb_xcc_id() { return (unsigned)__builtin_amdgcn_s_getreg((3 << 11) | 20) & 0xFu; }
#define XB_SPIN(cond, bar) do { unsigned _sp = 0; while (cond) { __builtin_amdgcn_s_sleep(1); \
    if ((++_sp & 255u) == 0u) { if (xb_ld(&(bar)[XB_TMO])) break; if (_sp > XB_SPIN_CAP) { atomicAdd(&(bar)[XB_TMO], 1u); break; } } } } while (0)

struct XcdBarrier {
    unsigned* bar; unsigned x;
    volatile LAS unsigned* st;
};

__device__ __forceinline__ XcdBarrier xcd_barrier_post(unsigned* bar, volatile LAS unsigned* st) {
    XcdBarrier b; b.bar = bar; b.x = xb_xcc_id(); b.st = st;
    if (threadIdx.x == 0) (void)xb_add(&bar[XB_XCNT(b.x)], 1u);
    return b;
}
__device__ __forceinline__ void xcd_barrier_complete(unsigned* bar, unsigned x, unsigned& nloc, unsigned& nx) {
    const unsigned G = gridDim.x * gridDim.y * gridDim.z;
    unsigned sum, cnt, mine, sp = 0u;
    for (;;) {
        sum = 0u; cnt = 0u; mine = 0u;
#pragma unroll
        for (unsigned j = 0; j < 16; ++j) { const unsigned c = xb_ld(&bar[XB_XCNT(j)]); sum += c; cnt += (c > 0u) ? 1u : 0u; mine = (j == x) ? c : mine; }
        if (sum == G) break;
        __builtin_amdgcn_s_sleep(1);
        if ((++sp & 255u) == 0u) { if (xb_ld(&bar[XB_TMO])) break; if (sp > XB_SPIN_CAP) { atomicAdd(&bar[XB_TMO], 1u); break; } }
    }
    nloc = mine > 0u ? mine : 1u; nx = cnt > 0u ? cnt : 1u;
}

__device__ __forceinline__ void xcd_barrier(const XcdBarrier& b) {
    asm volatile("s_waitcnt vmcnt(0)" ::: "memory");
    __syncthreads();
    if (threadIdx.x == 0) {
        unsigned* bar = b.bar;
        __builtin_amdgcn_s_waitcnt(0);
        unsigned nloc = b.st[0], nx = b.st[1];
        if (nloc == 0u) { xcd_barrier_complete(bar, b.x, nloc, nx); b.st[0] = nloc; b.st[1] = nx; }
        const unsigned old = xb_add(&bar[XB_XSUB(b.x)], 1u);
        const unsigned gen = old / nloc;
        if (old + 1u == (gen + 1u) * nloc) {
            __builtin_amdgcn_fence(__ATOMIC_RELEASE, "agent");
            asm volatile("s_waitcnt vmcnt(0)" ::: "memory");
            const unsigned og = xb_add(&bar[XB_TOP], 1u);
            const unsigned tg = og / nx;
            if (og + 1u == (tg + 1u) * nx) xb_add(&bar[XB_TOPGEN], 1u);
            else XB_SPIN(xb_ld(&bar[XB_TOPGEN]) == tg, bar);
            __builtin_amdgcn_fence(__ATOMIC_ACQUIRE, "agent");
            xb_add(&bar[XB_XGEN(b.x)], 1u);
            asm volatile("s_waitcnt vmcnt(0)" ::: "memory");
        } else {
            XB_SPIN(xb_ld(&bar[XB_XGEN(b.x)]) == gen, bar);
            __builtin_amdgcn_fence(__ATOMIC_ACQUIRE, "agent");
            asm volatile("s_waitcnt vmcnt(0)" ::: "memory");
        }
    }
    __syncthreads();
}

constexpr int NWAVES = 8, LDS_BYTES = 131072 + 256, LDS_MISC = 131072;
constexpr size_t WS_CTL = 16 * MiB + 512 * 1024, CTL_BYTES = 16384;
#ifndef DSA_REPS
#define DSA_REPS 1
#endif
#ifndef BAND_REPS
#define BAND_REPS 1
#endif
#ifndef BAND_NQ
#define BAND_NQ 2
#endif
#ifndef G6_REPS
#define G6_REPS 1
#endif
#ifndef ATT_REPS
#define ATT_REPS 1
#endif
#ifndef PREP_REPS
#define PREP_REPS 1
#endif
constexpr int NPHASE = 10 * DEPTH_ + 1;
static_assert(C_LDS_END <= LDS_BYTES && 8 * 8448 <= LDS_BYTES, "LDS map");
struct Args { const float* in[14]; float* out; unsigned char* ws; int lo, hi; };
__global__ void __launch_bounds__(NWAVES * 64, 2) mega(Args a) {
    extern __shared__ __attribute__((aligned(16))) unsigned char lds_raw[];
    LAS unsigned char* lds = (LAS unsigned char*)lds_raw;
    const int wave = __builtin_amdgcn_readfirstlane((int)threadIdx.x >> 6);
#define OTID() ({ int t_ = threadIdx.x; asm volatile("" : "+v"(t_)); t_; })
#define LANE() (OTID() & 63)
#define GTID() (vcu * NWAVES * 64 + OTID())
    const int G = gridDim.x, bx = blockIdx.x, vcu = (G % 8 == 0) ? (bx % 8) * (G / 8) + bx / 8 : bx;
    const int gw = vcu * NWAVES + wave, ngw = G * NWAVES, ngt = G * NWAVES * 64;
    Ptrs p;
    p.x = a.in[0]; p.pos = (const int*)a.in[1]; p.w_in = a.in[2]; p.sink = a.in[3];  p.w_out = a.in[7];
    p.f1i = a.in[8]; p.f1o = a.in[9]; p.f2i = a.in[10]; p.f2o = a.in[11]; p.lng = a.in[12]; p.lnb = a.in[13];
    unsigned char* ws = a.ws;
    p.Y = a.out; p.stats = (float*)(ws + WS_STATS); p.cosT = (float*)(ws + WS_ROPE); p.sinT = p.cosT + (size_t)T_ * 32; p.ones = (float*)(ws + WS_LNV); p.zeros = p.ones + 1024;
    p.aux = (float*)(ws + WS_AUX); p.LSE = (float*)(ws + WS_LSE); p.Yb = (bf16_t*)(ws + WS_YB); p.Wb = (bf16_t*)(ws + WS_W); p.BIG = (bf16_t*)(ws + WS_BIG); p.OB = (bf16_t*)(ws + WS_OBUF); p.ACX = (bf16_t*)(ws + WS_ACX);
#if !MK_MULTI
    cg::grid_group grid = cg::this_grid();
    if (threadIdx.x < 64) ((LAS unsigned*)(lds + LDS_MISC))[threadIdx.x] = 0u;
    __syncthreads();
    XcdBarrier xbar = xcd_barrier_post((unsigned*)(a.ws + WS_CTL), (volatile LAS unsigned*)(lds + LDS_MISC));
#endif
    const int lo = a.lo, hi = a.hi;
#define IN(k) (lo <= (k) && (k) < hi)
#if MK_MULTI
#define SEAM(k) do { } while (0)
#else
#define SEAM(k) do { if (IN(k) && IN((k) + 1)) { if ((k) == 0) grid.sync(); else xcd_barrier(xbar); } } while (0)
#endif
    for (int l = 0; l < DEPTH_; ++l) {
        const int pb = 10 * l;
        const int s0 = 3 * l;
        const float* gp; const float* bp;
        if (IN(pb + 0)) for (int rep_ = 0; rep_ < PREP_REPS; ++rep_) {
#ifndef NO_PREP
 prep_layer(p, a.in, l, lds, gw, ngw, wave, LANE()); if (l == 0) prologue(p, GTID(), ngt);
#endif
 }
        SEAM(pb + 0);
        if (IN(pb + 1)) {
#ifndef NO_G1
 pg8::Gemm g{p.Yb, p.Wb + WE_1, D_, D_}; pg8::StaticOrder S; S.init(T_, 2 * FF_, G, bx);
            EpiSwiglu E{p.BIG, p.stats + (size_t)((s0 + 1) & 1) * T_ * 32, p.aux + AUX_G1, p.aux + AUX_B1};
            pg8::gemm_phase<EpiSwiglu, pg8::StaticOrder, true, true>(lds, g, S, E);
#endif
        }
        SEAM(pb + 1);
        if (IN(pb + 2)) {
#ifndef NO_G2
 pg8::Gemm g{p.BIG, p.Wb + WE_2, FF_, FF_}; pg8::StaticOrder S; S.init(T_, D_, G, bx);
            gp = (l == 0) ? p.ones : p.lng + (size_t)((l - 1) * 3 + 2) * D_; bp = (l == 0) ? p.zeros : p.lnb + (size_t)((l - 1) * 3 + 2) * D_;
            EpiResid E{(l == 0) ? p.x : p.Y, p.Y, p.Yb, p.stats + (size_t)((s0 + 1) & 1) * T_ * 32, p.stats + (size_t)(s0 & 1) * T_ * 32, gp, bp, 0.5f};
            pg8::gemm_phase<EpiResid, pg8::StaticOrder, true, true>(lds, g, S, E);
#endif
        }
        SEAM(pb + 2);
        if (IN(pb + 3)) {
#ifndef NO_G3
 pg8::Gemm g{p.Yb, p.Wb + WE_3, D_, D_}; pg8::StaticOrder S; S.init(T_, NP_, G, bx);
            EpiProj E{p.BIG, p.stats + (size_t)(s0 & 1) * T_ * 32, p.aux + AUX_G3, p.aux + AUX_B3, p.cosT, p.sinT};
            pg8::gemm_phase<EpiProj, pg8::StaticOrder, true, true>(lds, g, S, E);
#endif
        }
        SEAM(pb + 3);
        if (IN(pb + 4)) for (int rep_ = 0; rep_ < ATT_REPS; ++rep_) {
#ifndef NO_DSA
            for (int dr_ = 0; dr_ < DSA_REPS; ++dr_) for (int idx = vcu; idx < NB_ * 128; idx += G) { const int k = idx >> 8, v = idx & 255, b = (v >> 5) + 8 * (k & 1), c32 = v & 31, k2 = k >> 1, blk = 32 * k2 + ((k2 & 1) ? 31 - c32 : c32);
                dsa_unit(b, blk, p.BIG, p.OB, lds, wave, OTID()); }
#endif
#ifndef NO_BAND
            LAS unsigned char* vl = lds + C_VST + wave * 4096;
            for (int br_ = 0; br_ < BAND_REPS; ++br_) for (int u = gw; u < 4 * NB_ * 8 * (SEQ_ / (16 * BAND_NQ)); u += ngw) band_unit<BAND_NQ>(u, p.BIG, p.OB, p.ACX, p.LSE, p.sink + l * 8, vl, LANE());
#endif
        }
        SEAM(pb + 4);
        if (IN(pb + 5)) {
#ifndef NO_G5
 combine_a(p, GTID(), ngt);
            pg8::Gemm g{p.Yb, p.Wb + WE_4, D_, D_}; pg8::StaticOrder S; S.init(T_, NG_, G, bx);
            EpiGate E{p.BIG, p.stats + (size_t)(s0 & 1) * T_ * 32, p.aux + AUX_G4, p.aux + AUX_B4};
            pg8::gemm_phase<EpiGate, pg8::StaticOrder, true, true>(lds, g, S, E);
#endif
        }
        SEAM(pb + 5);
        if (IN(pb + 6)) for (int rep_ = 0; rep_ < G6_REPS; ++rep_) {
#ifndef NO_G6
 pg8::Gemm g{p.OB, p.Wb + WE_5, NO_, NO_}; pg8::StaticOrder S; S.init(T_, D_, G, bx);
            EpiBranch E{p.BIG, p.ACX};
            pg8::gemm_phase<EpiBranch, pg8::StaticOrder, true, true>(lds, g, S, E);
#endif
        }
        SEAM(pb + 6);
        if (IN(pb + 7)) {
#ifndef NO_G7
 pg8::Gemm g{p.ACX, p.Wb + WE_6, D_, D_}; pg8::StaticOrder S; S.init(T_, D_, G, bx);
            EpiResid E{p.Y, p.Y, p.Yb, p.stats + (size_t)(s0 & 1) * T_ * 32, p.stats + (size_t)((s0 + 1) & 1) * T_ * 32, p.lng + (size_t)(l * 3 + 0) * D_, p.lnb + (size_t)(l * 3 + 0) * D_, 1.0f};
            pg8::gemm_phase<EpiResid, pg8::StaticOrder, true, true>(lds, g, S, E);
#endif
        }
        SEAM(pb + 7);
        if (IN(pb + 8)) {
#ifndef NO_G8
 pg8::Gemm g{p.Yb, p.Wb + WE_7, D_, D_}; pg8::StaticOrder S; S.init(T_, 2 * FF_, G, bx);
            EpiSwiglu E{p.BIG, p.stats + (size_t)((s0 + 1) & 1) * T_ * 32, p.aux + AUX_G7, p.aux + AUX_B7};
            pg8::gemm_phase<EpiSwiglu, pg8::StaticOrder, true, true>(lds, g, S, E);
#endif
        }
        SEAM(pb + 8);
        if (IN(pb + 9)) {
#ifndef NO_G9
 pg8::Gemm g{p.BIG, p.Wb + WE_8, FF_, FF_}; pg8::StaticOrder S; S.init(T_, D_, G, bx);
            EpiResid E{p.Y, p.Y, p.Yb, p.stats + (size_t)((s0 + 1) & 1) * T_ * 32, p.stats + (size_t)(s0 & 1) * T_ * 32, p.lng + (size_t)(l * 3 + 1) * D_, p.lnb + (size_t)(l * 3 + 1) * D_, 0.5f};
            pg8::gemm_phase<EpiResid, pg8::StaticOrder, true, true>(lds, g, S, E);
#endif
        }
        SEAM(pb + 9);
    }
    if (IN(10 * DEPTH_)) final_ln(p, p.stats + (size_t)T_ * 32, p.lng + (size_t)((DEPTH_ - 1) * 3 + 2) * D_, p.lnb + (size_t)((DEPTH_ - 1) * 3 + 2) * D_, gw, ngw, LANE());
#undef IN
#undef SEAM
}

extern "C" void kernel_launch(void* const* d_in, const int* in_sizes, int n_in, void* d_out, int out_size, void* d_ws, size_t ws_size, hipStream_t stream) {
    static int grid = 0;
    if (grid == 0) {
        if (n_in != 14 || in_sizes[0] != T_ * D_ || out_size != T_ * D_ || ws_size < WS_END) { fprintf(stderr, "kernel_launch: unexpected shapes/workspace (n_in %d, ws %zu, need %zu)\n", n_in, ws_size, (size_t)WS_END); grid = -1; return; }
        int dev = 0, cus = 0, per_cu = 0;
        if (hipGetDevice(&dev) != hipSuccess || hipDeviceGetAttribute(&cus, hipDeviceAttributeMultiprocessorCount, dev) != hipSuccess) { grid = -1; return; }
        if (hipFuncSetAttribute((const void*)mega, hipFuncAttributeMaxDynamicSharedMemorySize, LDS_BYTES) != hipSuccess) { fprintf(stderr, "kernel_launch: hipFuncSetAttribute failed\n"); grid = -1; return; }
        if (hipOccupancyMaxActiveBlocksPerMultiprocessor(&per_cu, (const void*)mega, NWAVES * 64, LDS_BYTES) != hipSuccess || per_cu < 1) { fprintf(stderr, "kernel_launch: occupancy query says %d\n", per_cu); per_cu = 1; }
        (void)hipGetLastError();
        grid = cus * 1;
    }
    if (grid < 0) return;
    Args a{};
    for (int i = 0; i < 14; ++i) a.in[i] = (const float*)d_in[i];
    a.out = (float*)d_out; a.ws = (unsigned char*)d_ws;
#if MK_MULTI
    for (int ph = 0; ph < NPHASE; ++ph) { a.lo = ph; a.hi = ph + 1; hipLaunchKernelGGL(mega, dim3(grid), dim3(NWAVES * 64), LDS_BYTES, stream, a); }
#else
    a.lo = 0; a.hi = NPHASE;
    if (hipMemsetAsync((char*)d_ws + WS_CTL, 0, CTL_BYTES, stream) != hipSuccess) { fprintf(stderr, "kernel_launch: memset failed\n"); return; }
    void* args[] = {&a};
    hipError_t e = hipLaunchCooperativeKernel((const void*)mega, dim3(grid), dim3(NWAVES * 64), args, LDS_BYTES, stream);
    if (e != hipSuccess) fprintf(stderr, "kernel_launch: cooperative launch failed: %s (grid %d)\n", hipGetErrorString(e), grid);
#endif
}
```

Baseline: 11.45 ms.

## Store GEMM activation operands in 256x64 blocked tiles for contiguous A loads

Activations consumed as GEMM A operands (Yb, SwiGLU hidden, gated branch mix) are now written in a blocked layout of 256-row by 64-column tiles, so each K-step of an A-tile load reads one contiguous 32 KiB chunk. The point is to make A staging loads more DRAM/TLB friendly than strided row-major reads. Epilogues are also restructured to hoist gamma/beta and LN-stat loads and to batch stores after the computation. The band-attention unit order is simplified to a plain divide. Any other reader of Yb, BIG or ACX that still assumes row-major layout, such as the attention or combine paths, would read wrong data.

```diff
diff --git a/kernel.hip b/kernel.hip
--- a/kernel.hip
+++ b/kernel.hip
@@ -62,6 +62,8 @@
     mu = s1 * (1.0f / 1024.0f); const float var = fmaxf(s2 * (1.0f / 1024.0f) - mu * mu, 0.f); rstd = rsqrtf(var + LN_EPS_);
 }
 
+__device__ __forceinline__ size_t blk_off(int r, int c, int K) { return (size_t)(r >> 8) * 256 * K + (size_t)(c >> 6) * (256 * 64) + (size_t)((r & 255) * 64 + (c & 63)); }
+
 namespace pg8 {
 #define PG8_LAS __attribute__((address_space(3)))
 constexpr int BM = 256, BK = 64, HALF = 128, HTB = HALF * BK * 2, STAGE_BYTES = 8 * HTB, NXCD = 8, WGM = 8;
@@ -69,7 +71,7 @@
 __host__ __device__ __forceinline__ void stage_rc(int b, int& R, int& C) { const int st = b / 1024, sb = b % 1024, swz = sb ^ (((sb >> 9) & 1) << 5); R = (st >> 1) * 16 + swz / 64; C = (st & 1) * 32 + (swz % 64) / 2; }
 __host__ __device__ __forceinline__ int perm32(int rho) { const int n = rho >> 4, i = rho & 15; return 8 * (i >> 2) + 4 * n + (i & 3); }
 struct Unit { int pm, pn, ac; };
-struct Gemm { const bf16_t* A; const bf16_t* Bt; int lda, K; };
+struct Gemm { const bf16_t* A; const bf16_t* Bt; int lda, K, blk; };
 struct StaticOrder {
     int nM, nN, nwg, G, c;
     __device__ void init(int M, int N, int G_, int c_) { nM = M / BM; nN = N / BM; nwg = nM * nN; G = G_; c = c_; }
@@ -98,9 +100,9 @@
 #pragma unroll
     for (int i = 0; i < 2; ++i) { int R, C; stage_rc(tid * 16 + i * 8192, R, C); const int Rb = Epi::PERM ? ((R & ~31) + perm32(R & 31)) : R;
         voffA[i] = (unsigned)(R * LDA + C) * 2u; voffB[i] = (unsigned)(Rb * K + C) * 2u; }
-    const size_t kstep = (size_t)(BK * 2);
+    const size_t kstepB = (size_t)(BK * 2), kstepA = g.blk ? (size_t)(BM * BK * 2) : kstepB;
     const size_t hstepB = (size_t)HALF * K * 2, hstepA = (size_t)HALF * LDA * 2;
-    const size_t tstepA = 2 * hstepA, tstepB = 2 * hstepB;
+    const size_t tstepA = g.blk ? (size_t)BM * K * 2 : 2 * hstepA, tstepB = 2 * hstepB;
     const unsigned ldsw = (unsigned)wid * 1024u;
     const int aoff = lds_byte(wr * 64 + fr, fq * 8), boff = lds_byte(wc * 32 + fr, fq * 8);
 #define PG8_SA(b, h) (((b) * 2 + (h)) * HTB)
@@ -133,13 +135,13 @@
         PG8_STAGE(PG8_SB(0, 0), cB, voffB); PG8_STAGE(PG8_SB(0, 1), cB + hstepB, voffB); PG8_STAGE(PG8_SA(0, 0), cA, voffA); PG8_STAGE(PG8_SA(0, 1), cA + hstepA, voffA);
         if (wr == 1) PG8_BAR;
         PG8_WAIT_V(2); PG8_BAR;
-        PG8_STAGE(PG8_SB(1, 0), cB + kstep, voffB); PG8_STAGE(PG8_SA(1, 0), cA + kstep, voffA); PG8_STAGE(PG8_SB(1, 1), cB + hstepB + kstep, voffB);
+        PG8_STAGE(PG8_SB(1, 0), cB + kstepB, voffB); PG8_STAGE(PG8_SA(1, 0), cA + kstepA, voffA); PG8_STAGE(PG8_SB(1, 1), cB + hstepB + kstepB, voffB);
         PG8_WAIT_V(6); PG8_BAR;
     } else {
         PG8_STAGE(PG8_SB(0, 0), cB, voffB); PG8_STAGE(PG8_SA(0, 0), cA, voffA); PG8_STAGE(PG8_SB(0, 1), cB + hstepB, voffB); PG8_STAGE(PG8_SA(0, 1), cA + hstepA, voffA);
         if (wr == 1) PG8_BAR;
         PG8_WAIT_V(4); PG8_BAR;
-        PG8_STAGE(PG8_SB(1, 0), cB + kstep, voffB); PG8_STAGE(PG8_SA(1, 0), cA + kstep, voffA); PG8_STAGE(PG8_SB(1, 1), cB + hstepB + kstep, voffB);
+        PG8_STAGE(PG8_SB(1, 0), cB + kstepB, voffB); PG8_STAGE(PG8_SA(1, 0), cA + kstepA, voffA); PG8_STAGE(PG8_SB(1, 1), cB + hstepB + kstepB, voffB);
         PG8_WAIT_V(6); PG8_BAR;
     }
     for (;;) {
@@ -148,9 +150,9 @@
         for (int t = 0; t < nt; t += 2) {
             if constexpr (Epi::MIDK) { if (t == 8 || t == 16) E.mid(acc, cur, t, wr, wc, fr, fq); }
             const bool last = (t == nt - 2);
-            const char* a1 = cA + (size_t)(t + 1) * kstep;
-            const char* a2 = last ? nA : cA + (size_t)(t + 2) * kstep; const char* b2 = last ? nB : cB + (size_t)(t + 2) * kstep;
-            const char* a3 = a2 + kstep; const char* b3 = b2 + kstep;
+            const char* a1 = cA + (size_t)(t + 1) * kstepA;
+            const char* a2 = last ? nA : cA + (size_t)(t + 2) * kstepA; const char* b2 = last ? nB : cB + (size_t)(t + 2) * kstepB;
+            const char* a3 = a2 + kstepA; const char* b3 = b2 + kstepB;
             if (last && has_next) S.a_ready(nxt);
             if constexpr (SP2) {
             PG8_LDB(B0, 0, 0); PG8_LDB(B1, 0, 1); PG8_SCHED; PG8_LDA(At, 0, 0); PG8_STAGE(PG8_SA(1, 1), a1 + hstepA, voffA);
@@ -235,17 +237,23 @@
     bf16_t* H; const float* st; const float* gW; const float* bW;
     __device__ __forceinline__ void operator()(const f32x4 (&acc)[2][2][4][2], const pg8::Unit& u, int wr, int wc, int fr, int fq) const {
         const int row0 = u.pm * 256 + wr * 64 + fr, cl = wc * 32 + fq * 8, cB0 = u.pn * 256 + cl;
-#pragma unroll
-        for (int ai = 0; ai < 2; ++ai) { float mu4[4], rs4[4]; row_stats4(st, row0 + ai * 128, fq, mu4, rs4);
-#pragma unroll
-            for (int m = 0; m < 4; ++m) { const int row = row0 + ai * 128 + m * 16; const float mu = mu4[m], rs = rs4[m];
-                f32x4 g0[2], g1[2], b0[2], b1[2];
-#pragma unroll
-                for (int n = 0; n < 2; ++n) { g0[n] = *(const f32x4*)(gW + cB0 + 4 * n); g1[n] = *(const f32x4*)(gW + cB0 + 128 + 4 * n); b0[n] = *(const f32x4*)(bW + cB0 + 4 * n); b1[n] = *(const f32x4*)(bW + cB0 + 128 + 4 * n); }
-                f32x4 h[2];
+        f32x4 g0[2], g1[2], b0[2], b1[2];
+#pragma unroll
+        for (int n = 0; n < 2; ++n) { g0[n] = *(const f32x4*)(gW + cB0 + 4 * n); g1[n] = *(const f32x4*)(gW + cB0 + 128 + 4 * n); b0[n] = *(const f32x4*)(bW + cB0 + 4 * n); b1[n] = *(const f32x4*)(bW + cB0 + 128 + 4 * n); }
+        float muA[4], rsA[4], muB[4], rsB[4]; row_stats4(st, row0, fq, muA, rsA); row_stats4(st, row0 + 128, fq, muB, rsB);
+        u32x4 ow[2][4];
+#pragma unroll
+        for (int ai = 0; ai < 2; ++ai)
+#pragma unroll
+            for (int m = 0; m < 4; ++m) { const float mu = ai ? muB[m] : muA[m], rs = ai ? rsB[m] : rsA[m]; f32x4 h[2];
 #pragma unroll
                 for (int n = 0; n < 2; ++n) { const f32x4 zg = (acc[ai][0][m][n] - g0[n] * mu) * rs + b0[n], zu = (acc[ai][1][m][n] - g1[n] * mu) * rs + b1[n]; h[n] = silu_mul(zg, zu); }
-                *(u32x4*)(H + (size_t)row * FF_ + u.pn * 128 + cl) = pack8(h[0], h[1]); asm volatile("" ::: "memory"); } }
+                ow[ai][m] = pack8(h[0], h[1]); }
+        asm volatile("" ::: "memory");
+#pragma unroll
+        for (int ai = 0; ai < 2; ++ai)
+#pragma unroll
+            for (int m = 0; m < 4; ++m) *(u32x4*)(H + blk_off(row0 + ai * 128 + m * 16, u.pn * 128 + cl, FF_)) = ow[ai][m];
     }
 };
 struct EpiResid {
@@ -263,7 +271,7 @@
 #pragma unroll
                     for (int n = 0; n < 2; ++n) { const f32x4 yo = *(const f32x4*)(yi + 4 * n), gvv = *(const f32x4*)(g + col0 + bj * 128 + 4 * n), bvv = *(const f32x4*)(b + col0 + bj * 128 + 4 * n); v[n] = (((yo - mu) * rs) * gvv + bvv) * ALPHA_ + acc[ai][bj][m][n] * sc;
                         *(f32x4*)(yp + 4 * n) = v[n]; s1 += (v[n][0] + v[n][1]) + (v[n][2] + v[n][3]); s2 += (v[n][0] * v[n][0] + v[n][1] * v[n][1]) + (v[n][2] * v[n][2] + v[n][3] * v[n][3]); }
-                    *(u32x4*)(Yb + (size_t)row * D_ + col0 + bj * 128) = pack8(v[0], v[1]); }
+                    *(u32x4*)(Yb + blk_off(row, col0 + bj * 128, D_)) = pack8(v[0], v[1]); }
                 s1 = xsum32(xsum16(s1)); s2 = xsum32(xsum16(s2));
                 if (fq == 0) *(f32x2*)(stn + (size_t)row * 32 + (u.pn * 4 + wc) * 2) = (f32x2){s1, s2}; asm volatile("" ::: "memory"); } }
     }
@@ -306,17 +314,24 @@
     bf16_t* G; const float* st; const float* gW; const float* bW;
     __device__ __forceinline__ void operator()(const f32x4 (&acc)[2][2][4][2], const pg8::Unit& u, int wr, int wc, int fr, int fq) const {
         const int row0 = u.pm * 256 + wr * 64 + fr, cl = wc * 32 + fq * 8, cB0 = u.pn * 256 + cl;
-#pragma unroll
-        for (int ai = 0; ai < 2; ++ai) { float mu4[4], rs4[4]; row_stats4(st, row0 + ai * 128, fq, mu4, rs4);
-#pragma unroll
-            for (int m = 0; m < 4; ++m) { const int row = row0 + ai * 128 + m * 16; const float mu = mu4[m], rs = rs4[m];
+        f32x4 gg[2][2], bb[2][2];
+#pragma unroll
+        for (int bj = 0; bj < 2; ++bj)
+#pragma unroll
+            for (int n = 0; n < 2; ++n) { gg[bj][n] = *(const f32x4*)(gW + cB0 + bj * 128 + 4 * n); bb[bj][n] = *(const f32x4*)(bW + cB0 + bj * 128 + 4 * n); }
+        float muA[4], rsA[4], muB[4], rsB[4]; row_stats4(st, row0, fq, muA, rsA); row_stats4(st, row0 + 128, fq, muB, rsB);
+#pragma unroll
+        for (int ai = 0; ai < 2; ++ai)
+#pragma unroll
+            for (int m = 0; m < 4; ++m) { const float mu = ai ? muB[m] : muA[m], rs = ai ? rsB[m] : rsA[m];
 #pragma unroll
                 for (int bj = 0; bj < 2; ++bj) { f32x4 z[2];
 #pragma unroll
-                    for (int n = 0; n < 2; ++n) { z[n] = (acc[ai][bj][m][n] - *(const f32x4*)(gW + cB0 + bj * 128 + 4 * n) * mu) * rs + *(const f32x4*)(bW + cB0 + bj * 128 + 4 * n);
+                    for (int n = 0; n < 2; ++n) { z[n] = (acc[ai][bj][m][n] - gg[bj][n] * mu) * rs + bb[bj][n];
 #pragma unroll
                         for (int e = 0; e < 4; ++e) z[n][e] = sigmoid_f(z[n][e]); }
-                    *(u32x4*)(G + (size_t)row * NG_ + cB0 + bj * 128) = pack8(z[0], z[1]); } asm volatile("" ::: "memory"); } }
+                    *(u32x4*)(G + (size_t)(row0 + ai * 128 + m * 16) * NG_ + cB0 + bj * 128) = pack8(z[0], z[1]); }
+                asm volatile("" ::: "memory"); }
     }
 };
 struct EpiBranch {
@@ -340,14 +355,21 @@
     }
     __device__ __forceinline__ void operator()(const f32x4 (&acc)[2][2][4][2], const pg8::Unit& u, int wr, int wc, int fr, int fq) const {
         const int row0 = u.pm * 256 + wr * 64 + fr, col0 = u.pn * 256 + wc * 32 + fq * 8;
+        u32x4 gw[2][4][2];
 #pragma unroll
         for (int ai = 0; ai < 2; ++ai)
 #pragma unroll
-            for (int m = 0; m < 4; ++m) { const int row = row0 + ai * 128 + m * 16;
-#pragma unroll
-                for (int bj = 0; bj < 2; ++bj) { f32x4 ga, gb; unpack8(*(const u32x4*)(G + (size_t)row * NG_ + 2048 + col0 + bj * 128), ga, gb);
-                    *(u32x4*)(Mg + (size_t)row * D_ + col0 + bj * 128) = pack8(ga * acc[ai][bj][m][0], gb * acc[ai][bj][m][1]); }
-                asm volatile("" ::: "memory"); }
+            for (int m = 0; m < 4; ++m)
+#pragma unroll
+                for (int bj = 0; bj < 2; ++bj) gw[ai][m][bj] = *(const u32x4*)(G + (size_t)(row0 + ai * 128 + m * 16) * NG_ + 2048 + col0 + bj * 128);
+        asm volatile("" ::: "memory");
+#pragma unroll
+        for (int ai = 0; ai < 2; ++ai)
+#pragma unroll
+            for (int m = 0; m < 4; ++m)
+#pragma unroll
+                for (int bj = 0; bj < 2; ++bj) { f32x4 ga, gb; unpack8(gw[ai][m][bj], ga, gb);
+                    *(u32x4*)(Mg + blk_off(row0 + ai * 128 + m * 16, col0 + bj * 128, D_)) = pack8(ga * acc[ai][bj][m][0], gb * acc[ai][bj][m][1]); }
     }
 };
 
@@ -473,8 +495,7 @@
 __device__ __forceinline__ void band_unit(int u, const bf16_t* P, bf16_t* OB, bf16_t* ACX, float* LSE, const float* sink, LAS unsigned char* vl, int lane_in) {
     int lane = lane_in; asm volatile("" : "+v"(lane));
     constexpr int UQ = 16 * NQ, TPS = SEQ_ / UQ, UPC = NB_ * 8 * TPS;
-    static_assert(UPC == 4096, "unit order below assumes 64-query units");
-    const int q_ = u >> 11, cfg = q_ & 3, rr = (u & 2047) + 2048 * (q_ >> 2), b = rr / (8 * TPS), h = (rr / TPS) & 7, ts = rr % TPS;
+    const int cfg = u / UPC, rr = u % UPC, b = rr / (8 * TPS), h = (rr / TPS) & 7, ts = rr % TPS;
     const int d = (cfg == 1) ? 4 : (cfg == 2) ? 16 : 1, tpc = TPS / d, cls = ts / tpc, it = ts % tpc, q0 = UQ * it, W = (cfg == 3) ? 127 : 128;
     const int qcol = (cfg < 3) ? PC_QA + h * 64 : PC_QB + h * 64, kcol = (cfg < 3) ? PC_KA + h * 64 : PC_KB + (h >> 2) * 64, vcol = (cfg < 3) ? PC_VA + h * 64 : PC_VB + (h >> 2) * 64;
     const size_t rowbase = (size_t)b * SEQ_ + cls, kst = (size_t)d * NP_;
@@ -761,7 +782,7 @@
 __device__ __forceinline__ double rope_inv(int i) { return ROPE_INV[i]; }
 __device__ __forceinline__ void prologue(const Ptrs& p, int gtid, int ngt) {
     for (size_t c = gtid; c < (size_t)T_ * D_ / 8; c += ngt) { const f32x4 a = *(const f32x4*)(p.x + c * 8), b = *(const f32x4*)(p.x + c * 8 + 4);
-        *(u32x4*)(p.Yb + c * 8) = pack8(a, b); }
+        *(u32x4*)(p.Yb + blk_off((int)(c >> 7), (int)(c & 127) * 8, D_)) = pack8(a, b); }
     for (size_t c = gtid; c < (size_t)T_ * 8; c += ngt) { f32x4 v = (f32x4){0.f, 0.f, 0.f, 0.f}; if ((c & 7) == 0) v[1] = 1024.0f * (1.0f - LN_EPS_); *(f32x4*)(p.stats + (size_t)T_ * 32 + c * 4) = v; }
     for (size_t c = gtid; c < (size_t)T_ * 32; c += ngt) { const int t = (int)(c >> 5), i = (int)(c & 31); const double ang = (double)p.pos[t] * rope_inv(i);
         const double rev = ang * 0.15915494309189535; const double fr = rev - rint(rev); const float r = (float)(fr * 6.283185307179586);
@@ -916,7 +937,7 @@
         SEAM(pb + 0);
         if (IN(pb + 1)) {
 #ifndef NO_G1
- pg8::Gemm g{p.Yb, p.Wb + WE_1, D_, D_}; pg8::StaticOrder S; S.init(T_, 2 * FF_, G, bx);
+ pg8::Gemm g{p.Yb, p.Wb + WE_1, 64, D_, 1}; pg8::StaticOrder S; S.init(T_, 2 * FF_, G, bx);
             EpiSwiglu E{p.BIG, p.stats + (size_t)((s0 + 1) & 1) * T_ * 32, p.aux + AUX_G1, p.aux + AUX_B1};
             pg8::gemm_phase<EpiSwiglu, pg8::StaticOrder, true, true>(lds, g, S, E);
 #endif
@@ -924,7 +945,7 @@
         SEAM(pb + 1);
         if (IN(pb + 2)) {
 #ifndef NO_G2
- pg8::Gemm g{p.BIG, p.Wb + WE_2, FF_, FF_}; pg8::StaticOrder S; S.init(T_, D_, G, bx);
+ pg8::Gemm g{p.BIG, p.Wb + WE_2, 64, FF_, 1}; pg8::StaticOrder S; S.init(T_, D_, G, bx);
             gp = (l == 0) ? p.ones : p.lng + (size_t)((l - 1) * 3 + 2) * D_; bp = (l == 0) ? p.zeros : p.lnb + (size_t)((l - 1) * 3 + 2) * D_;
             EpiResid E{(l == 0) ? p.x : p.Y, p.Y, p.Yb, p.stats + (size_t)((s0 + 1) & 1) * T_ * 32, p.stats + (size_t)(s0 & 1) * T_ * 32, gp, bp, 0.5f};
             pg8::gemm_phase<EpiResid, pg8::StaticOrder, true, true>(lds, g, S, E);
@@ -933,7 +954,7 @@
         SEAM(pb + 2);
         if (IN(pb + 3)) {
 #ifndef NO_G3
- pg8::Gemm g{p.Yb, p.Wb + WE_3, D_, D_}; pg8::StaticOrder S; S.init(T_, NP_, G, bx);
+ pg8::Gemm g{p.Yb, p.Wb + WE_3, 64, D_, 1}; pg8::StaticOrder S; S.init(T_, NP_, G, bx);
             EpiProj E{p.BIG, p.stats + (size_t)(s0 & 1) * T_ * 32, p.aux + AUX_G3, p.aux + AUX_B3, p.cosT, p.sinT};
             pg8::gemm_phase<EpiProj, pg8::StaticOrder, true, true>(lds, g, S, E);
 #endif
@@ -953,7 +974,7 @@
         if (IN(pb + 5)) {
 #ifndef NO_G5
  combine_a(p, GTID(), ngt);
-            pg8::Gemm g{p.Yb, p.Wb + WE_4, D_, D_}; pg8::StaticOrder S; S.init(T_, NG_, G, bx);
+            pg8::Gemm g{p.Yb, p.Wb + WE_4, 64, D_, 1}; pg8::StaticOrder S; S.init(T_, NG_, G, bx);
             EpiGate E{p.BIG, p.stats + (size_t)(s0 & 1) * T_ * 32, p.aux + AUX_G4, p.aux + AUX_B4};
             pg8::gemm_phase<EpiGate, pg8::StaticOrder, true, true>(lds, g, S, E);
 #endif
@@ -961,7 +982,7 @@
         SEAM(pb + 5);
         if (IN(pb + 6)) for (int rep_ = 0; rep_ < G6_REPS; ++rep_) {
 #ifndef NO_G6
- pg8::Gemm g{p.OB, p.Wb + WE_5, NO_, NO_}; pg8::StaticOrder S; S.init(T_, D_, G, bx);
+ pg8::Gemm g{p.OB, p.Wb + WE_5, NO_, NO_, 0}; pg8::StaticOrder S; S.init(T_, D_, G, bx);
             EpiBranch E{p.BIG, p.ACX};
             pg8::gemm_phase<EpiBranch, pg8::StaticOrder, true, true>(lds, g, S, E);
 #endif
@@ -969,7 +990,7 @@
         SEAM(pb + 6);
         if (IN(pb + 7)) {
 #ifndef NO_G7
- pg8::Gemm g{p.ACX, p.Wb + WE_6, D_, D_}; pg8::StaticOrder S; S.init(T_, D_, G, bx);
+ pg8::Gemm g{p.ACX, p.Wb + WE_6, 64, D_, 1}; pg8::StaticOrder S; S.init(T_, D_, G, bx);
             EpiResid E{p.Y, p.Y, p.Yb, p.stats + (size_t)(s0 & 1) * T_ * 32, p.stats + (size_t)((s0 + 1) & 1) * T_ * 32, p.lng + (size_t)(l * 3 + 0) * D_, p.lnb + (size_t)(l * 3 + 0) * D_, 1.0f};
             pg8::gemm_phase<EpiResid, pg8::StaticOrder, true, true>(lds, g, S, E);
 #endif
@@ -977,7 +998,7 @@
         SEAM(pb + 7);
         if (IN(pb + 8)) {
 #ifndef NO_G8
- pg8::Gemm g{p.Yb, p.Wb + WE_7, D_, D_}; pg8::StaticOrder S; S.init(T_, 2 * FF_, G, bx);
+ pg8::Gemm g{p.Yb, p.Wb + WE_7, 64, D_, 1}; pg8::StaticOrder S; S.init(T_, 2 * FF_, G, bx);
             EpiSwiglu E{p.BIG, p.stats + (size_t)((s0 + 1) & 1) * T_ * 32, p.aux + AUX_G7, p.aux + AUX_B7};
             pg8::gemm_phase<EpiSwiglu, pg8::StaticOrder, true, true>(lds, g, S, E);
 #endif
@@ -985,7 +1006,7 @@
         SEAM(pb + 8);
         if (IN(pb + 9)) {
 #ifndef NO_G9
- pg8::Gemm g{p.BIG, p.Wb + WE_8, FF_, FF_}; pg8::StaticOrder S; S.init(T_, D_, G, bx);
+ pg8::Gemm g{p.BIG, p.Wb + WE_8, 64, FF_, 1}; pg8::StaticOrder S; S.init(T_, D_, G, bx);
             EpiResid E{p.Y, p.Y, p.Yb, p.stats + (size_t)((s0 + 1) & 1) * T_ * 32, p.stats + (size_t)(s0 & 1) * T_ * 32, p.lng + (size_t)(l * 3 + 1) * D_, p.lnb + (size_t)(l * 3 + 1) * D_, 0.5f};
             pg8::gemm_phase<EpiResid, pg8::StaticOrder, true, true>(lds, g, S, E);
 #endif
```

Result: faster. 11.14 ms (-2.7%).
